# Performance work log

Measured on AMD Instinct MI355X. Metric: run time of the kernel, lower is better.

Reference implementation:

```python
"""Conditioned hybrid decoder trunk: 4 layers of a causal hybrid stack.

Even layers: one combined input projection feeds two parallel head groups,
  A = LongNet-style dilated sliding-window attention, mixture of (window, dilation)
      pairs (128,1), (512,4), (2048,16), merged by softmax denominators, and
  B = Griffin RG-LRU recurrent branch (width-4 causal depthwise conv, block-diagonal
      gates, gated linear recurrence) multiplied by a GeLU gate branch.
  Outputs are concatenated and mapped by one output projection.
Odd layers: one combined input projection feeds
  C = sliding-window (128) grouped-query attention with learned per-head sinks,
      computed in banded 128-query blocks, and
  D = S5-style complex-diagonal MIMO state-space layer (ZOH, associative scan) + GLU.
  Outputs are concatenated and mapped by one output projection.
Every layer: RMSNorm pre-norm + adaLN shift/scale/gate from conditioning c for both the
mixer and the gated ConvFFN channel mixer (causal depthwise conv width 3). Final RMSNorm.

Inputs:  x (BATCH, SEQ, D_MODEL) f32, c (BATCH, D_MODEL) f32, positions (BATCH, SEQ) int32,
         plus all parameters (see setup_inputs).
Output:  (BATCH, SEQ, D_MODEL).
"""
import math
import jax, jax.numpy as jnp
from jax import lax

D_MODEL = 2048
BATCH = 4
SEQ = 2048
DEPTH = 4

N_EVEN = (DEPTH + 1) // 2
N_ODD = DEPTH // 2
BLOCK = 128
ROPE_THETA = 10000.0
NORM_EPS = 1e-6

A_HEAD_DIM = 128
A_HEADS = D_MODEL // 2 // A_HEAD_DIM
A_WIDTH = A_HEADS * A_HEAD_DIM
A_PATTERNS = ((128, 1), (512, 4), (2048, 16))
B_WIDTH = D_MODEL // 2
B_BLOCKS = 8
B_BLOCK_DIM = B_WIDTH // B_BLOCKS
B_CONV = 4
LRU_C = 8.0
EVEN_IN = 3 * A_WIDTH + 2 * B_WIDTH
EVEN_MIX = A_WIDTH + B_WIDTH

C_HEAD_DIM = 64
C_HEADS = D_MODEL // 2 // C_HEAD_DIM
C_KV_HEADS = C_HEADS // 8
C_GROUP = C_HEADS // C_KV_HEADS
C_WIDTH = C_HEADS * C_HEAD_DIM
C_KV_WIDTH = C_KV_HEADS * C_HEAD_DIM
C_WINDOW = 128
D_WIDTH = D_MODEL // 2
D_GROUP_DIM = 16
D_GROUPS = D_WIDTH // D_GROUP_DIM
D_STATE = 64
ODD_IN = C_WIDTH + 2 * C_KV_WIDTH + D_WIDTH
ODD_MIX = C_WIDTH + D_WIDTH

D_FF = ((8 * D_MODEL // 3 + 127) // 128) * 128
FFN_CONV = 3


F32 = jnp.float32


def rmsnorm(x, g):
    x32 = x.astype(F32)
    y = x32 * lax.rsqrt(jnp.mean(x32 * x32, axis=-1, keepdims=True) + NORM_EPS)
    return (y * g.astype(F32)).astype(x.dtype)


def modulate(h, shift, scale):
    return (h.astype(F32) * (1.0 + scale[:, None]) + shift[:, None]).astype(h.dtype)


def rope(x, positions):
    half = x.shape[-1] // 2
    inv = ROPE_THETA ** (-jnp.arange(half, dtype=F32) / half)
    ang = positions.astype(F32)[..., None] * inv
    cos, sin = jnp.cos(ang)[:, :, None, :], jnp.sin(ang)[:, :, None, :]
    x1, x2 = x[..., :half].astype(F32), x[..., half:].astype(F32)
    return jnp.concatenate([x1 * cos - x2 * sin, x2 * cos + x1 * sin], axis=-1)


def causal_dwconv(x, w, b):
    k, s = w.shape[0], x.shape[1]
    xp = jnp.pad(x, ((0, 0), (k - 1, 0), (0, 0)))
    out = b
    for i in range(k):
        out = out + w[i] * xp[:, i:i + s]
    return out


def linear_scan(a, b):
    def combine(l, r):
        al, bl = l
        ar, br = r
        return ar * al, ar * bl + br
    _, h = lax.associative_scan(combine, (a, b), axis=1)
    return h


def banded_window_attention(q, k, v, max_dist):
    '''Causal window softmax attention in banded query blocks.
    q: (N, R, L, Dh) (R query heads share one k/v head), k, v: (N, L, Dh).
    Query t attends keys t-max_dist .. t. Returns normalised output (N, R, L, Dh)
    and log-sum-exp of the scores (N, R, L).'''
    n, r, l, dh = q.shape
    blk = min(BLOCK, l)
    nb = l // blk
    pad = -(-max_dist // blk) * blk
    span = pad + blk
    kp = jnp.pad(k.astype(F32), ((0, 0), (pad, 0), (0, 0)))
    vp = jnp.pad(v.astype(F32), ((0, 0), (pad, 0), (0, 0)))
    idx = jnp.arange(nb)[:, None] * blk + jnp.arange(span)[None, :]
    kb, vb = kp[:, idx], vp[:, idx]
    qb = q.astype(F32).reshape(n, r, nb, blk, dh)
    s = jnp.einsum('nrbqd,nbkd->nrbqk', qb, kb) * (dh ** -0.5)
    qi = jnp.arange(blk)[:, None]
    kj = jnp.arange(span)[None, :]
    dist = qi + pad - kj
    kpos = jnp.arange(nb)[:, None, None] * blk + kj[None] - pad
    valid = (dist >= 0) & (dist <= max_dist) & (kpos >= 0)
    s = jnp.where(valid, s, -jnp.inf)
    m = jnp.max(s, axis=-1, keepdims=True)
    p = jnp.exp(s - m)
    den = jnp.sum(p, axis=-1)
    o = jnp.einsum('nrbqk,nbkd->nrbqd', p, vb) / den[..., None]
    lse = m[..., 0] + jnp.log(den)
    return o.reshape(n, r, l, dh), lse.reshape(n, r, l)


def dilated_window_attention(q, k, v):
    b, s, h, dh = q.shape
    outs, lses = [], []
    for window, dil in A_PATTERNS:
        l = s // dil
        def to_sub(t):
            return t.reshape(b, l, dil, h, dh).transpose(0, 2, 3, 1, 4).reshape(b * dil * h, l, dh)
        o, lse = banded_window_attention(to_sub(q)[:, None], to_sub(k), to_sub(v), window // dil)
        outs.append(o.reshape(b, dil, h, l, dh).transpose(0, 3, 1, 2, 4).reshape(b, s, h, dh))
        lses.append(lse.reshape(b, dil, h, l).transpose(0, 3, 1, 2).reshape(b, s, h))
    w = jax.nn.softmax(jnp.stack(lses, axis=0), axis=0)
    return jnp.einsum('pbsh,pbshd->bshd', w, jnp.stack(outs, axis=0))


def rg_lru(xb, conv_w, conv_b, ga_w, ga_b, gx_w, gx_b, lam):
    b, s, _ = xb.shape
    xc = causal_dwconv(xb.astype(F32), conv_w.astype(F32), conv_b.astype(F32))
    xh = xc.reshape(b, s, B_BLOCKS, B_BLOCK_DIM)
    r = jax.nn.sigmoid(jnp.einsum('bshi,hij->bshj', xh, ga_w.astype(F32)).reshape(b, s, B_WIDTH) + ga_b.astype(F32))
    i = jax.nn.sigmoid(jnp.einsum('bshi,hij->bshj', xh, gx_w.astype(F32)).reshape(b, s, B_WIDTH) + gx_b.astype(F32))
    log_a = -LRU_C * r * jax.nn.softplus(-lam.astype(F32))
    a = jnp.exp(log_a)
    mult = jnp.sqrt(-jnp.expm1(2.0 * log_a))
    return linear_scan(a, mult * (i * xc))


def sink_window_attention(q, k, v, sinks):
    b, s, _, dh = q.shape
    qg = q.reshape(b, s, C_KV_HEADS, C_GROUP, dh).transpose(0, 2, 3, 1, 4).reshape(b * C_KV_HEADS, C_GROUP, s, dh)
    kg = k.transpose(0, 2, 1, 3).reshape(b * C_KV_HEADS, s, dh)
    vg = v.transpose(0, 2, 1, 3).reshape(b * C_KV_HEADS, s, dh)
    o, lse = banded_window_attention(qg, kg, vg, C_WINDOW - 1)
    sink = sinks.astype(F32).reshape(1, C_KV_HEADS, C_GROUP, 1)
    keep = jax.nn.sigmoid(lse.reshape(b, C_KV_HEADS, C_GROUP, s) - sink)
    o = o.reshape(b, C_KV_HEADS, C_GROUP, s, dh) * keep[..., None]
    return o.transpose(0, 3, 1, 2, 4).reshape(b, s, C_WIDTH)


def s5_ssm(u, a_re, a_im, b_re, b_im, c_re, c_im, d_skip, log_dt, glu_w, glu_b):
    b, s, _ = u.shape
    u32 = u.astype(F32).reshape(b, s, D_GROUPS, D_GROUP_DIM)
    lam = lax.complex(a_re.astype(F32), a_im.astype(F32))
    dt = jnp.exp(log_dt.astype(F32))[:, None]
    a_bar = jnp.exp(lam * dt)
    b_mat = lax.complex(b_re.astype(F32), b_im.astype(F32))
    b_bar = ((a_bar - 1.0) / lam)[..., None] * b_mat
    bu = jnp.einsum('bsgc,gpc->bsgp', u32.astype(jnp.complex64), b_bar)
    state = linear_scan(jnp.broadcast_to(a_bar, bu.shape), bu)
    c_mat = lax.complex(c_re.astype(F32), c_im.astype(F32))
    y = jnp.einsum('bsgp,gcp->bsgc', state, c_mat).real + d_skip.astype(F32).reshape(D_GROUPS, D_GROUP_DIM) * u32
    z = jax.nn.gelu(y.reshape(b, s, D_WIDTH))
    return z * jax.nn.sigmoid(z @ glu_w.astype(F32) + glu_b.astype(F32))


def even_mixer(h, positions, w_in, conv_w, conv_b, ga_w, ga_b, gx_w, gx_b, lam, w_out):
    b, s, _ = h.shape
    proj = h @ w_in
    q, k, v, xb, yb = jnp.split(proj, [A_WIDTH, 2 * A_WIDTH, 3 * A_WIDTH, 3 * A_WIDTH + B_WIDTH], axis=-1)
    q = rope(q.reshape(b, s, A_HEADS, A_HEAD_DIM), positions)
    k = rope(k.reshape(b, s, A_HEADS, A_HEAD_DIM), positions)
    attn = dilated_window_attention(q, k, v.reshape(b, s, A_HEADS, A_HEAD_DIM)).reshape(b, s, A_WIDTH)
    lru = rg_lru(xb, conv_w, conv_b, ga_w, ga_b, gx_w, gx_b, lam) * jax.nn.gelu(yb.astype(F32))
    return jnp.concatenate([attn, lru], axis=-1).astype(h.dtype) @ w_out


def odd_mixer(h, positions, w_in, sinks, a_re, a_im, b_re, b_im, c_re, c_im, d_skip, log_dt, glu_w, glu_b, w_out):
    b, s, _ = h.shape
    proj = h @ w_in
    q, k, v, u = jnp.split(proj, [C_WIDTH, C_WIDTH + C_KV_WIDTH, C_WIDTH + 2 * C_KV_WIDTH], axis=-1)
    q = rope(q.reshape(b, s, C_HEADS, C_HEAD_DIM), positions)
    k = rope(k.reshape(b, s, C_KV_HEADS, C_HEAD_DIM), positions)
    attn = sink_window_attention(q, k, v.reshape(b, s, C_KV_HEADS, C_HEAD_DIM), sinks)
    ssm = s5_ssm(u, a_re, a_im, b_re, b_im, c_re, c_im, d_skip, log_dt, glu_w, glu_b)
    return jnp.concatenate([attn, ssm], axis=-1).astype(h.dtype) @ w_out


def conv_ffn(h, w_in, conv_w, conv_b, w_out):
    u = causal_dwconv((h @ w_in).astype(F32), conv_w.astype(F32), conv_b.astype(F32))
    g, v = jnp.split(u, 2, axis=-1)
    return (jax.nn.gelu(g) * v).astype(h.dtype) @ w_out


def setup_inputs(seed: int = 0) -> dict:
    key = jax.random.key(seed)
    ks = iter(jax.random.split(key, 48))

    def nrm(shape, scale):
        return scale * jax.random.normal(next(ks), shape, F32)

    def unif(shape, lo, hi):
        return jax.random.uniform(next(ks), shape, F32, lo, hi)

    x = nrm((BATCH, SEQ, D_MODEL), 1.0)
    c = nrm((BATCH, D_MODEL), 1.0)
    positions = (jax.random.randint(next(ks), (BATCH, 1), 0, 1024, dtype=jnp.int32)
                 + jnp.arange(SEQ, dtype=jnp.int32)[None, :])
    gate_offset = jnp.repeat(jnp.array([0.0, 0.0, 1.0, 0.0, 0.0, 1.0], F32), D_MODEL)
    ada_w = nrm((DEPTH, D_MODEL, 6 * D_MODEL), 0.1 * D_MODEL ** -0.5)
    ada_b = nrm((DEPTH, 6 * D_MODEL), 0.02) + gate_offset
    norm_mix = 1.0 + nrm((DEPTH, D_MODEL), 0.05)
    norm_ffn = 1.0 + nrm((DEPTH, D_MODEL), 0.05)
    norm_final = 1.0 + nrm((D_MODEL,), 0.05)

    ev_w_in = nrm((N_EVEN, D_MODEL, EVEN_IN), D_MODEL ** -0.5)
    ev_conv_w = nrm((N_EVEN, B_CONV, B_WIDTH), B_CONV ** -0.5)
    ev_conv_b = nrm((N_EVEN, B_WIDTH), 0.02)
    ev_gate_a_w = nrm((N_EVEN, B_BLOCKS, B_BLOCK_DIM, B_BLOCK_DIM), B_BLOCK_DIM ** -0.5)
    ev_gate_a_b = nrm((N_EVEN, B_WIDTH), 0.02)
    ev_gate_x_w = nrm((N_EVEN, B_BLOCKS, B_BLOCK_DIM, B_BLOCK_DIM), B_BLOCK_DIM ** -0.5)
    ev_gate_x_b = nrm((N_EVEN, B_WIDTH), 0.02)
    a_pow_c = unif((N_EVEN, B_WIDTH), 0.9, 0.999)
    a_base = a_pow_c ** (1.0 / LRU_C)
    ev_lambda = jnp.log(a_base) - jnp.log1p(-a_base)
    ev_w_out = nrm((N_EVEN, EVEN_MIX, D_MODEL), EVEN_MIX ** -0.5)

    od_w_in = nrm((N_ODD, D_MODEL, ODD_IN), D_MODEL ** -0.5)
    od_sinks = 3.0 + nrm((N_ODD, C_HEADS), 1.0)
    od_a_re = -0.5 + nrm((N_ODD, D_GROUPS, D_STATE), 0.01)
    od_a_im = math.pi * jnp.arange(D_STATE, dtype=F32) + nrm((N_ODD, D_GROUPS, D_STATE), 0.01)
    od_b_re = nrm((N_ODD, D_GROUPS, D_STATE, D_GROUP_DIM), (2.0 * D_GROUP_DIM) ** -0.5)
    od_b_im = nrm((N_ODD, D_GROUPS, D_STATE, D_GROUP_DIM), (2.0 * D_GROUP_DIM) ** -0.5)
    od_c_re = nrm((N_ODD, D_GROUPS, D_GROUP_DIM, D_STATE), (2.0 * D_STATE) ** -0.5)
    od_c_im = nrm((N_ODD, D_GROUPS, D_GROUP_DIM, D_STATE), (2.0 * D_STATE) ** -0.5)
    od_d = nrm((N_ODD, D_WIDTH), 0.5)
    od_log_dt = unif((N_ODD, D_GROUPS), math.log(1e-3), math.log(1e-1))
    od_glu_w = nrm((N_ODD, D_WIDTH, D_WIDTH), D_WIDTH ** -0.5)
    od_glu_b = nrm((N_ODD, D_WIDTH), 0.02)
    od_w_out = nrm((N_ODD, ODD_MIX, D_MODEL), ODD_MIX ** -0.5)

    ffn_w_in = nrm((DEPTH, D_MODEL, 2 * D_FF), D_MODEL ** -0.5)
    ffn_conv_w = nrm((DEPTH, FFN_CONV, 2 * D_FF), FFN_CONV ** -0.5)
    ffn_conv_b = nrm((DEPTH, 2 * D_FF), 0.02)
    ffn_w_out = nrm((DEPTH, D_FF, D_MODEL), D_FF ** -0.5)

    return {'x': x, 'c': c, 'positions': positions,
            'ada_w': ada_w, 'ada_b': ada_b, 'norm_mix': norm_mix, 'norm_ffn': norm_ffn, 'norm_final': norm_final,
            'ev_w_in': ev_w_in, 'ev_conv_w': ev_conv_w, 'ev_conv_b': ev_conv_b,
            'ev_gate_a_w': ev_gate_a_w, 'ev_gate_a_b': ev_gate_a_b, 'ev_gate_x_w': ev_gate_x_w, 'ev_gate_x_b': ev_gate_x_b,
            'ev_lambda': ev_lambda, 'ev_w_out': ev_w_out,
            'od_w_in': od_w_in, 'od_sinks': od_sinks, 'od_a_re': od_a_re, 'od_a_im': od_a_im,
            'od_b_re': od_b_re, 'od_b_im': od_b_im, 'od_c_re': od_c_re, 'od_c_im': od_c_im,
            'od_d': od_d, 'od_log_dt': od_log_dt, 'od_glu_w': od_glu_w, 'od_glu_b': od_glu_b, 'od_w_out': od_w_out,
            'ffn_w_in': ffn_w_in, 'ffn_conv_w': ffn_conv_w, 'ffn_conv_b': ffn_conv_b, 'ffn_w_out': ffn_w_out}


def reference(x, c, positions, ada_w, ada_b, norm_mix, norm_ffn, norm_final,
              ev_w_in, ev_conv_w, ev_conv_b, ev_gate_a_w, ev_gate_a_b, ev_gate_x_w, ev_gate_x_b, ev_lambda, ev_w_out,
              od_w_in, od_sinks, od_a_re, od_a_im, od_b_re, od_b_im, od_c_re, od_c_im, od_d, od_log_dt,
              od_glu_w, od_glu_b, od_w_out,
              ffn_w_in, ffn_conv_w, ffn_conv_b, ffn_w_out):
    cond = jax.nn.silu(c.astype(F32))
    for layer in range(DEPTH):
        mod = cond @ ada_w[layer].astype(F32) + ada_b[layer].astype(F32)
        sh1, sc1, g1, sh2, sc2, g2 = jnp.split(mod, 6, axis=-1)
        h = modulate(rmsnorm(x, norm_mix[layer]), sh1, sc1)
        if layer % 2 == 0:
            e = layer // 2
            y = even_mixer(h, positions, ev_w_in[e], ev_conv_w[e], ev_conv_b[e], ev_gate_a_w[e], ev_gate_a_b[e],
                           ev_gate_x_w[e], ev_gate_x_b[e], ev_lambda[e], ev_w_out[e])
        else:
            o = layer // 2
            y = odd_mixer(h, positions, od_w_in[o], od_sinks[o], od_a_re[o], od_a_im[o], od_b_re[o], od_b_im[o],
                          od_c_re[o], od_c_im[o], od_d[o], od_log_dt[o], od_glu_w[o], od_glu_b[o], od_w_out[o])
        x = x + (g1[:, None] * y.astype(F32)).astype(x.dtype)
        h = modulate(rmsnorm(x, norm_ffn[layer]), sh2, sc2)
        f = conv_ffn(h, ffn_w_in[layer], ffn_conv_w[layer], ffn_conv_b[layer], ffn_w_out[layer])
        x = x + (g2[:, None] * f.astype(F32)).astype(x.dtype)
    return rmsnorm(x, norm_final)
```

## Files before the change

kernel.hip:

```cpp
#include <hip/hip_runtime.h>
#include <cstdio>
#include <cstdint>
namespace pg8 {
#define PG8_LAS __attribute__((address_space(3)))
typedef unsigned short bf16_t;
typedef short bf16x8 __attribute__((ext_vector_type(8)));
typedef float f32x4 __attribute__((ext_vector_type(4)));
typedef unsigned u32x4 __attribute__((ext_vector_type(4)));
typedef unsigned u32x2 __attribute__((ext_vector_type(2)));
constexpr int BM = 256, BK = 64, HALF = 128, HTB = HALF * BK * 2  , STAGE_BYTES = 8 * HTB, NXCD = 8, WGM = 8;

__host__ __device__ __forceinline__ int lds_byte(int r, int c) { const int st = (r >> 4) * 2 + (c >> 5), rr = r & 15, cc = c & 31, ob = rr * 64 + cc * 2; return st * 1024 + (ob ^ (((ob >> 9) & 1) << 5)); }
__host__ __device__ __forceinline__ void stage_rc(int b, int& R, int& C) { const int st = b / 1024, sb = b % 1024, swz = sb ^ (((sb >> 9) & 1) << 5); R = (st >> 1) * 16 + swz / 64; C = (st & 1) * 32 + (swz % 64) / 2; }
__host__ __device__ __forceinline__ int perm32(int rho) { const int n = rho >> 4, i = rho & 15; return 8 * (i >> 2) + 4 * n + (i & 3); }

struct Unit { int pm, pn; };
struct Gemm { const bf16_t* A; const bf16_t* Bt; int M, N, K; };

struct StaticOrder {
    int nM, nN, nwg, G, c;
    __host__ __device__ void init(int M, int N, int G_, int c_) { nM = M / BM; nN = N / BM; nwg = nM * nN; G = G_; c = c_; }
    __host__ __device__ bool next(int i, Unit& u) const {
        const long L = (long)i * G + c; if (L >= nwg) return false;
        int wgid = (int)L; { const int q = nwg / NXCD, r = nwg % NXCD, xcd = wgid % NXCD, off = wgid / NXCD; wgid = (xcd < r ? xcd * (q + 1) : r * (q + 1) + (xcd - r) * q) + off; }
        const int nig = WGM * nN, gid = wgid / nig, fm = gid * WGM, gsz = (nM - fm) < WGM ? (nM - fm) : WGM;
        u.pm = fm + ((wgid % nig) % gsz); u.pn = (wgid % nig) / gsz; return true;
    }
    __device__ __forceinline__ void a_ready(const Unit&) const {}
    __device__ __forceinline__ void done(const Unit&) const {}
};

__device__ __forceinline__ unsigned cvt_pk_bf16(float lo, float hi) { unsigned r; asm volatile("v_cvt_pk_bf16_f32 %0, %1, %2" : "=v"(r) : "v"(lo), "v"(hi)); return r; }
__device__ __forceinline__ u32x4 pack8(const f32x4 a, const f32x4 b) { u32x4 w; w.x = cvt_pk_bf16(a[0], a[1]); w.y = cvt_pk_bf16(a[2], a[3]); w.z = cvt_pk_bf16(b[0], b[1]); w.w = cvt_pk_bf16(b[2], b[3]); return w; }
__device__ __forceinline__ float bf_lo(unsigned w) { return __uint_as_float(w << 16); }
__device__ __forceinline__ float bf_hi(unsigned w) { return __uint_as_float(w & 0xffff0000u); }
__device__ __forceinline__ float gelu_tanh(float x) {
    const float u = x * (0.7978845608f + 0.0356774081f * x * x);
    const float e = __builtin_amdgcn_exp2f(-2.885390082f * u);
    return x * __builtin_amdgcn_rcpf(1.0f + e);
}
__device__ __forceinline__ f32x4 gelu4(const f32x4 v) { return (f32x4){gelu_tanh(v[0]), gelu_tanh(v[1]), gelu_tanh(v[2]), gelu_tanh(v[3])}; }
__device__ __forceinline__ float sigmoidf_fast(float x) { return __builtin_amdgcn_rcpf(1.0f + __builtin_amdgcn_exp2f(-1.4426950409f * x)); }

struct EpiStore {
    static constexpr bool PERM = true, AFTER_DRAIN = false;
    bf16_t* O; int ldc;
    __device__ __forceinline__ void operator()(const f32x4 (&acc)[2][2][4][2], const Unit& u, int wr, int wc, int fr, int fq) const {
        const int row0 = u.pm * BM + wr * 64 + fr, col0 = u.pn * BM + wc * 32 + 8 * fq;
#pragma unroll
        for (int ai = 0; ai < 2; ++ai)
#pragma unroll
            for (int m = 0; m < 4; ++m) { bf16_t* rowp = O + (size_t)(row0 + ai * HALF + m * 16) * ldc + col0;
#pragma unroll
                for (int bj = 0; bj < 2; ++bj) *(u32x4*)(rowp + bj * HALF) = pack8(acc[ai][bj][m][0], acc[ai][bj][m][1]); }
    }
};

struct EpiEvenIn {
    static constexpr bool PERM = true, AFTER_DRAIN = false;
    bf16_t *Q; const float *cosT, *sinT; float qscale;
    __device__ __forceinline__ void operator()(const f32x4 (&acc)[2][2][4][2], const Unit& u, int wr, int wc, int fr, int fq) const {
        const int row0 = u.pm * BM + wr * 64 + fr;
        if (u.pn < 8) {
            bf16_t* dst = Q + (size_t)(u.pn >> 2) * (8u << 20); const float sc = (u.pn < 4) ? qscale : 1.0f;
            const int head = (u.pn & 3) * 2 + (wc >> 1), i0 = (wc & 1) * 32 + 8 * fq;
#pragma unroll
            for (int ai = 0; ai < 2; ++ai)
#pragma unroll
                for (int m = 0; m < 4; ++m) { const int row = row0 + ai * HALF + m * 16;
                    const f32x4 c0 = *(const f32x4*)(cosT + (size_t)row * 64 + i0), c1 = *(const f32x4*)(cosT + (size_t)row * 64 + i0 + 4);
                    const f32x4 s0 = *(const f32x4*)(sinT + (size_t)row * 64 + i0), s1 = *(const f32x4*)(sinT + (size_t)row * 64 + i0 + 4);
                    const f32x4 a0 = acc[ai][0][m][0], a1 = acc[ai][0][m][1], b0 = acc[ai][1][m][0], b1 = acc[ai][1][m][1];
                    const f32x4 o10 = (a0 * c0 - b0 * s0) * sc, o11 = (a1 * c1 - b1 * s1) * sc, o20 = (b0 * c0 + a0 * s0) * sc, o21 = (b1 * c1 + a1 * s1) * sc;
                    bf16_t* rp = dst + (size_t)row * 1024 + head * 128 + i0;
                    *(u32x4*)(rp) = pack8(o10, o11); *(u32x4*)(rp + 64) = pack8(o20, o21); }
        } else {
            const int sel = (u.pn - 8) >> 2; bf16_t* dst = Q + (size_t)(u.pn >> 2) * (8u << 20); const int col0 = (u.pn & 3) * 256 + wc * 32 + 8 * fq;
#pragma unroll
            for (int ai = 0; ai < 2; ++ai)
#pragma unroll
                for (int m = 0; m < 4; ++m) { bf16_t* rowp = dst + (size_t)(row0 + ai * HALF + m * 16) * 1024 + col0;
#pragma unroll
                    for (int bj = 0; bj < 2; ++bj) { f32x4 v0 = acc[ai][bj][m][0], v1 = acc[ai][bj][m][1];
                        if (sel == 2) { v0 = gelu4(v0); v1 = gelu4(v1); }
                        *(u32x4*)(rowp + bj * HALF) = pack8(v0, v1); } }
        }
    }
};

struct EpiOddIn {
    static constexpr bool PERM = true, AFTER_DRAIN = false;
    bf16_t *Q, *K, *V, *U; const float *cosT, *sinT; float qscale;
    __device__ __forceinline__ void operator()(const f32x4 (&acc)[2][2][4][2], const Unit& u, int wr, int wc, int fr, int fq) const {
        const int row0 = u.pm * BM + wr * 64 + fr;
        if (u.pn < 4 || (u.pn == 4 && wc < 2)) {
            const bool isq = u.pn < 4; const float sc = isq ? qscale : 1.0f;
            bf16_t* dst = isq ? Q + (u.pn * 4 + wc) * 64 : K + wc * 64; const int pitch = isq ? 1024 : 128;
#pragma unroll
            for (int ai = 0; ai < 2; ++ai)
#pragma unroll
                for (int m = 0; m < 4; ++m) { const int row = row0 + ai * HALF + m * 16;
                    const f32x4 c0 = *(const f32x4*)(cosT + (size_t)row * 32 + 8 * fq), c1 = *(const f32x4*)(cosT + (size_t)row * 32 + 8 * fq + 4);
                    const f32x4 s0 = *(const f32x4*)(sinT + (size_t)row * 32 + 8 * fq), s1 = *(const f32x4*)(sinT + (size_t)row * 32 + 8 * fq + 4);
                    const f32x4 a0 = acc[ai][0][m][0], a1 = acc[ai][0][m][1], b0 = acc[ai][1][m][0], b1 = acc[ai][1][m][1];
                    const f32x4 o10 = (a0 * c0 - b0 * s0) * sc, o11 = (a1 * c1 - b1 * s1) * sc, o20 = (b0 * c0 + a0 * s0) * sc, o21 = (b1 * c1 + a1 * s1) * sc;
                    bf16_t* rp = dst + (size_t)row * pitch + 8 * fq;
                    *(u32x4*)(rp) = pack8(o10, o11); *(u32x4*)(rp + 32) = pack8(o20, o21); }
        } else if (u.pn == 4) {
#pragma unroll
            for (int ai = 0; ai < 2; ++ai)
#pragma unroll
                for (int m = 0; m < 4; ++m) { bf16_t* rowp = V + (size_t)(row0 + ai * HALF + m * 16) * 128 + (wc - 2) * 32 + 8 * fq;
#pragma unroll
                    for (int bj = 0; bj < 2; ++bj) *(u32x4*)(rowp + bj * 64) = pack8(acc[ai][bj][m][0], acc[ai][bj][m][1]); }
        } else {
            const int col0 = (u.pn - 5) * 256 + wc * 32 + 8 * fq;
#pragma unroll
            for (int ai = 0; ai < 2; ++ai)
#pragma unroll
                for (int m = 0; m < 4; ++m) { bf16_t* rowp = U + (size_t)(row0 + ai * HALF + m * 16) * 1024 + col0;
#pragma unroll
                    for (int bj = 0; bj < 2; ++bj) *(u32x4*)(rowp + bj * HALF) = pack8(acc[ai][bj][m][0], acc[ai][bj][m][1]); }
        }
    }
};

struct EpiResid {
    static constexpr bool PERM = false, AFTER_DRAIN = false;
    const float* base; float* out; const float* gate;
    __device__ __forceinline__ void operator()(const f32x4 (&acc)[2][2][4][2], const Unit& u, int wr, int wc, int fr, int fq) const {
        const int row0 = u.pm * BM + wr * 64 + fr, col0 = u.pn * BM + wc * 32 + 4 * fq; const float* gp = gate + (size_t)(u.pm >> 3) * 12288 + col0;
        f32x4 gv[2][2];
#pragma unroll
        for (int bj = 0; bj < 2; ++bj)
#pragma unroll
            for (int n = 0; n < 2; ++n) gv[bj][n] = *(const f32x4*)(gp + bj * HALF + n * 16);
#pragma unroll
        for (int ai = 0; ai < 2; ++ai)
#pragma unroll
            for (int m = 0; m < 4; ++m) { const size_t off = (size_t)(row0 + ai * HALF + m * 16) * 2048 + col0;
#pragma unroll
                for (int bj = 0; bj < 2; ++bj)
#pragma unroll
                    for (int n = 0; n < 2; ++n) { const f32x4 bs = *(const f32x4*)(base + off + bj * HALF + n * 16); *(f32x4*)(out + off + bj * HALF + n * 16) = bs + gv[bj][n] * acc[ai][bj][m][n]; } }
    }
};

struct EpiGlu {
    static constexpr bool PERM = true, AFTER_DRAIN = false;
    const bf16_t* Z; bf16_t* MIX; const float* gb;
    __device__ __forceinline__ void operator()(const f32x4 (&acc)[2][2][4][2], const Unit& u, int wr, int wc, int fr, int fq) const {
        const int row0 = u.pm * BM + wr * 64 + fr, col0 = u.pn * BM + wc * 32 + 8 * fq;
        f32x4 bv[2][2];
#pragma unroll
        for (int bj = 0; bj < 2; ++bj)
#pragma unroll
            for (int n = 0; n < 2; ++n) bv[bj][n] = *(const f32x4*)(gb + col0 + bj * HALF + 4 * n);
#pragma unroll
        for (int ai = 0; ai < 2; ++ai)
#pragma unroll
            for (int m = 0; m < 4; ++m) { const size_t row = (size_t)(row0 + ai * HALF + m * 16);
#pragma unroll
                for (int bj = 0; bj < 2; ++bj) { const u32x4 zr = *(const u32x4*)(Z + row * 1024 + col0 + bj * HALF);
                    const f32x4 v0 = acc[ai][bj][m][0] + bv[bj][0], v1 = acc[ai][bj][m][1] + bv[bj][1];
                    const f32x4 z0 = (f32x4){bf_lo(zr.x), bf_hi(zr.x), bf_lo(zr.y), bf_hi(zr.y)}, z1 = (f32x4){bf_lo(zr.z), bf_hi(zr.z), bf_lo(zr.w), bf_hi(zr.w)};
                    const f32x4 o0 = (f32x4){z0[0] * sigmoidf_fast(v0[0]), z0[1] * sigmoidf_fast(v0[1]), z0[2] * sigmoidf_fast(v0[2]), z0[3] * sigmoidf_fast(v0[3])};
                    const f32x4 o1 = (f32x4){z1[0] * sigmoidf_fast(v1[0]), z1[1] * sigmoidf_fast(v1[1]), z1[2] * sigmoidf_fast(v1[2]), z1[3] * sigmoidf_fast(v1[3])};
                    *(u32x4*)(MIX + row * 2048 + 1024 + col0 + bj * HALF) = pack8(o0, o1); } }
    }
};

__device__ __forceinline__ float dpp_ror1(float v) { return __builtin_bit_cast(float, __builtin_amdgcn_update_dpp(0, __builtin_bit_cast(int, v), 0x121, 0xf, 0xf, false)); }
__device__ __forceinline__ float dpp_ror2(float v) { return __builtin_bit_cast(float, __builtin_amdgcn_update_dpp(0, __builtin_bit_cast(int, v), 0x122, 0xf, 0xf, false)); }
__device__ __forceinline__ float dpp_shr1(float old, float v) { return __builtin_bit_cast(float, __builtin_amdgcn_update_dpp(__builtin_bit_cast(int, old), __builtin_bit_cast(int, v), 0x111, 0xf, 0xf, false)); }
__device__ __forceinline__ float dpp_shr2(float old, float v) { return __builtin_bit_cast(float, __builtin_amdgcn_update_dpp(__builtin_bit_cast(int, old), __builtin_bit_cast(int, v), 0x112, 0xf, 0xf, false)); }
struct EpiFfnIn {
    static constexpr bool PERM = true, AFTER_DRAIN = false;
    bf16_t* ACT; float* halo_first; float* halo_last; const float* cw; const float* cb; PG8_LAS float* exch;
    __device__ __forceinline__ void operator()(const f32x4 (&acc)[2][2][4][2], const Unit& u, int wr, int wc, int fr, int fq) const {
        const int jj0 = wc * 32 + 8 * fq, jcol = u.pn * 128 + jj0;
        if (fr >= 14) { const int r2 = fr - 14;
#pragma unroll
            for (int bj = 0; bj < 2; ++bj)
#pragma unroll
                for (int n = 0; n < 2; ++n) {
                    *(PG8_LAS f32x4*)(exch + ((wr * 2 + r2) * 2 + bj) * 128 + jj0 + 4 * n) = acc[0][bj][3][n];
                    if (wr == 0) *(PG8_LAS f32x4*)(exch + ((2 * 2 + r2) * 2 + bj) * 128 + jj0 + 4 * n) = acc[1][bj][3][n];
                    else *(f32x4*)(halo_last + ((size_t)(u.pm * 2 + r2) * 2 + bj) * 5504 + jcol + 4 * n) = acc[1][bj][3][n];
                } }
        if (wr == 0 && fr < 2) {
#pragma unroll
            for (int bj = 0; bj < 2; ++bj)
#pragma unroll
                for (int n = 0; n < 2; ++n) *(f32x4*)(halo_first + ((size_t)(u.pm * 2 + fr) * 2 + bj) * 5504 + jcol + 4 * n) = acc[0][bj][0][n]; }
        asm volatile("s_waitcnt lgkmcnt(0)" ::: "memory"); __builtin_amdgcn_s_barrier(); asm volatile("" ::: "memory");
        const bool seq_start = (u.pm & 7) == 0;
#pragma unroll
        for (int n = 0; n < 2; ++n) {
            f32x4 w0[2], w1[2], w2[2], bb[2];
#pragma unroll
            for (int bj = 0; bj < 2; ++bj) { const int col = bj * 5504 + jcol + 4 * n;
                w0[bj] = *(const f32x4*)(cw + col); w1[bj] = *(const f32x4*)(cw + 11008 + col); w2[bj] = *(const f32x4*)(cw + 22016 + col); bb[bj] = *(const f32x4*)(cb + col); }
#pragma unroll
            for (int ai = 0; ai < 2; ++ai) {
                f32x4 prev[2];
                const int slot = 2 * ai + wr - 1;
#pragma unroll
                for (int bj = 0; bj < 2; ++bj) prev[bj] = (slot >= 0) ? *(const PG8_LAS f32x4*)(exch + ((slot * 2 + (fr & 1)) * 2 + bj) * 128 + jj0 + 4 * n) : (f32x4){0.f, 0.f, 0.f, 0.f};
#pragma unroll
                for (int m = 0; m < 4; ++m) {
                    f32x4 cv[2];
#pragma unroll
                    for (int bj = 0; bj < 2; ++bj) { const f32x4 cur = acc[ai][bj][m][n]; f32x4 o;
#pragma unroll
                        for (int q = 0; q < 4; ++q) { const float um1 = dpp_shr1(dpp_ror1(prev[bj][q]), cur[q]), um2 = dpp_shr2(dpp_ror2(prev[bj][q]), cur[q]);
                            o[q] = bb[bj][q] + w0[bj][q] * um2 + w1[bj][q] * um1 + w2[bj][q] * cur[q]; }
                        cv[bj] = o; prev[bj] = cur; }
                    const f32x4 o0 = gelu4(cv[0]) * cv[1];
                    const bool skip = (ai == 0 && m == 0) && wr == 0 && fr < 2 && !seq_start;
                    if (!skip) { u32x2 w; w.x = cvt_pk_bf16(o0[0], o0[1]); w.y = cvt_pk_bf16(o0[2], o0[3]); *(u32x2*)(ACT + (size_t)(u.pm * BM + ai * HALF + wr * 64 + m * 16 + fr) * 5504 + jcol + 4 * n) = w; }
                }
            }
        }
    }
};
template <class Epi, class Sched, bool ALIGN_EPI = false, bool SP2 = false>
__device__ __forceinline__ void gemm_phase(PG8_LAS unsigned char* lds, const Gemm g, const Sched& S, const Epi& E) {
    int tid = threadIdx.x; asm volatile("" : "+v"(tid));
    const int wid = __builtin_amdgcn_readfirstlane(tid >> 6), lane = tid & 63, wr = wid >> 2, wc = wid & 3, fr = lane & 15, fq = lane >> 4;
    const int K = g.K, nt = K / BK;
    unsigned voffA[2], voffB[2];
#pragma unroll
    for (int i = 0; i < 2; ++i) { int R, C; stage_rc(tid * 16 + i * 8192, R, C); const int Rb = Epi::PERM ? ((R & ~31) + perm32(R & 31)) : R;
        voffA[i] = (unsigned)(R * K + C) * 2u; voffB[i] = (unsigned)(Rb * K + C) * 2u; }
    const size_t kstep = (size_t)(BK * 2);
    const size_t hstep = (size_t)HALF * K * 2;
    const size_t tstep = 2 * hstep;
    const unsigned ldsw = (unsigned)wid * 1024u;
    const int aoff = lds_byte(wr * 64 + fr, fq * 8), boff = lds_byte(wc * 32 + fr, fq * 8);
#define PG8_SA(b, h) (((b) * 2 + (h)) * HTB)
#define PG8_SB(b, h) ((4 + (b) * 2 + (h)) * HTB)
#define PG8_STAGE(bufoff, gbase, voff) do { _Pragma("unroll") for (int _i = 0; _i < 2; ++_i) \
        __builtin_amdgcn_global_load_lds((const unsigned*)((const char*)(gbase) + (voff)[_i]), (PG8_LAS unsigned*)(lds + (bufoff) + ldsw + _i * 8192), 16, 0, 0); } while (0)
#define PG8_LDA(dst, b, h) do { _Pragma("unroll") for (int m = 0; m < 4; ++m) _Pragma("unroll") for (int k = 0; k < 2; ++k) dst[m][k] = *(const PG8_LAS bf16x8*)(lds + PG8_SA(b, h) + aoff + m * 2048 + k * 1024); } while (0)
#define PG8_LDB(dst, b, h) do { _Pragma("unroll") for (int n = 0; n < 2; ++n) _Pragma("unroll") for (int k = 0; k < 2; ++k) dst[n][k] = *(const PG8_LAS bf16x8*)(lds + PG8_SB(b, h) + boff + n * 2048 + k * 1024); } while (0)
#define PG8_MMA(ai, bj, At, Bt) do { __builtin_amdgcn_s_setprio(1); _Pragma("unroll") for (int m = 0; m < 4; ++m) _Pragma("unroll") for (int n = 0; n < 2; ++n) _Pragma("unroll") for (int k = 0; k < 2; ++k) \
        acc[ai][bj][m][n] = __builtin_amdgcn_mfma_f32_16x16x32_bf16(Bt[n][k], At[m][k], acc[ai][bj][m][n], 0, 0, 0); __builtin_amdgcn_s_setprio(0); } while (0)
#define PG8_WAIT_V(n) asm volatile("s_waitcnt vmcnt(" #n ")" ::: "memory")
#define PG8_WAIT_L(n) asm volatile("s_waitcnt lgkmcnt(" #n ")" ::: "memory")
#define PG8_BAR __builtin_amdgcn_s_barrier()
#define PG8_SCHED __builtin_amdgcn_sched_barrier(0)
    Unit cur, nxt; int ui = 0;
    if (!S.next(0, cur)) return;
    f32x4 acc[2][2][4][2];
#pragma unroll
    for (int a = 0; a < 2; ++a)
#pragma unroll
        for (int b = 0; b < 2; ++b)
#pragma unroll
            for (int m = 0; m < 4; ++m)
#pragma unroll
                for (int n = 0; n < 2; ++n) acc[a][b][m][n] = (f32x4){0.f, 0.f, 0.f, 0.f};
    bf16x8 At[4][2], B0[2][2], B1[2][2];
    const char* cA = (const char*)g.A + (size_t)cur.pm * tstep; const char* cB = (const char*)g.Bt + (size_t)cur.pn * tstep;
    S.a_ready(cur);
    if constexpr (SP2) {
        PG8_STAGE(PG8_SB(0, 0), cB, voffB); PG8_STAGE(PG8_SB(0, 1), cB + hstep, voffB); PG8_STAGE(PG8_SA(0, 0), cA, voffA); PG8_STAGE(PG8_SA(0, 1), cA + hstep, voffA);
        if (wr == 1) PG8_BAR;
        PG8_WAIT_V(2); PG8_BAR;
        PG8_STAGE(PG8_SB(1, 0), cB + kstep, voffB); PG8_STAGE(PG8_SA(1, 0), cA + kstep, voffA); PG8_STAGE(PG8_SB(1, 1), cB + hstep + kstep, voffB);
        PG8_WAIT_V(6); PG8_BAR;
    } else {
        PG8_STAGE(PG8_SB(0, 0), cB, voffB); PG8_STAGE(PG8_SA(0, 0), cA, voffA); PG8_STAGE(PG8_SB(0, 1), cB + hstep, voffB); PG8_STAGE(PG8_SA(0, 1), cA + hstep, voffA);
        if (wr == 1) PG8_BAR;
        PG8_WAIT_V(4); PG8_BAR;
        PG8_STAGE(PG8_SB(1, 0), cB + kstep, voffB); PG8_STAGE(PG8_SA(1, 0), cA + kstep, voffA); PG8_STAGE(PG8_SB(1, 1), cB + hstep + kstep, voffB);
        PG8_WAIT_V(6); PG8_BAR;
    }
    for (;;) {
        const bool has_next = S.next(ui + 1, nxt);
        const char* nA = has_next ? (const char*)g.A + (size_t)nxt.pm * tstep : cA; const char* nB = has_next ? (const char*)g.Bt + (size_t)nxt.pn * tstep : cB;
        for (int t = 0; t < nt; t += 2) {
            const bool last = (t == nt - 2);
            const char* a1 = cA + (size_t)(t + 1) * kstep;
            const char* a2 = last ? nA : cA + (size_t)(t + 2) * kstep; const char* b2 = last ? nB : cB + (size_t)(t + 2) * kstep;
            const char* a3 = a2 + kstep; const char* b3 = b2 + kstep;
            if (last && has_next) S.a_ready(nxt);
            if constexpr (SP2) {
            PG8_LDB(B0, 0, 0); PG8_LDB(B1, 0, 1); PG8_SCHED; PG8_LDA(At, 0, 0); PG8_STAGE(PG8_SA(1, 1), a1 + hstep, voffA);
            PG8_WAIT_V(8); PG8_WAIT_L(0); PG8_BAR; PG8_MMA(0, 0, At, B0); PG8_MMA(0, 1, At, B1); PG8_BAR; PG8_SCHED;
            PG8_LDA(At, 0, 1); PG8_STAGE(PG8_SB(0, 0), b2, voffB); PG8_STAGE(PG8_SB(0, 1), b2 + hstep, voffB); PG8_STAGE(PG8_SA(0, 0), a2, voffA);
            PG8_WAIT_V(8); PG8_WAIT_L(0); PG8_BAR; PG8_MMA(1, 0, At, B0); PG8_MMA(1, 1, At, B1); PG8_BAR; PG8_SCHED;
            PG8_LDB(B0, 1, 0); PG8_LDB(B1, 1, 1); PG8_SCHED; PG8_LDA(At, 1, 0); PG8_STAGE(PG8_SA(0, 1), a2 + hstep, voffA);
            PG8_WAIT_V(8); PG8_WAIT_L(0); PG8_BAR; PG8_MMA(0, 0, At, B0); PG8_MMA(0, 1, At, B1); PG8_BAR; PG8_SCHED;
            PG8_LDA(At, 1, 1); PG8_STAGE(PG8_SB(1, 0), b3, voffB); PG8_STAGE(PG8_SB(1, 1), b3 + hstep, voffB); PG8_STAGE(PG8_SA(1, 0), a3, voffA);
            PG8_WAIT_V(8); PG8_WAIT_L(0); PG8_BAR; PG8_MMA(1, 0, At, B0); PG8_MMA(1, 1, At, B1); PG8_BAR; PG8_SCHED;
            } else {
            PG8_LDB(B0, 0, 0); PG8_SCHED; PG8_LDA(At, 0, 0); PG8_STAGE(PG8_SA(1, 1), a1 + hstep, voffA);
            PG8_WAIT_L(8); PG8_BAR; PG8_WAIT_L(0); PG8_MMA(0, 0, At, B0); PG8_BAR; PG8_SCHED;
            PG8_LDB(B1, 0, 1); PG8_STAGE(PG8_SB(0, 0), b2, voffB);
            PG8_BAR; PG8_WAIT_L(0); PG8_MMA(0, 1, At, B1); PG8_BAR;
            PG8_LDA(At, 0, 1); PG8_STAGE(PG8_SA(0, 0), a2, voffA);
            PG8_BAR; PG8_WAIT_L(0); PG8_MMA(1, 0, At, B0); PG8_BAR; PG8_SCHED;
            PG8_STAGE(PG8_SB(0, 1), b2 + hstep, voffB);
            PG8_WAIT_V(6); PG8_BAR; PG8_MMA(1, 1, At, B1); PG8_BAR;
            PG8_LDB(B0, 1, 0); PG8_SCHED; PG8_LDA(At, 1, 0); PG8_STAGE(PG8_SA(0, 1), a2 + hstep, voffA);
            PG8_WAIT_L(8); PG8_BAR; PG8_WAIT_L(0); PG8_MMA(0, 0, At, B0); PG8_BAR; PG8_SCHED;
            PG8_LDB(B1, 1, 1); PG8_STAGE(PG8_SB(1, 0), b3, voffB);
            PG8_BAR; PG8_WAIT_L(0); PG8_MMA(0, 1, At, B1); PG8_BAR;
            PG8_LDA(At, 1, 1); PG8_STAGE(PG8_SA(1, 0), a3, voffA);
            PG8_BAR; PG8_WAIT_L(0); PG8_MMA(1, 0, At, B0); PG8_BAR; PG8_SCHED;
            PG8_STAGE(PG8_SB(1, 1), b3 + hstep, voffB);
            PG8_WAIT_V(6); PG8_BAR; PG8_MMA(1, 1, At, B1); PG8_BAR;
            }
        }
        if constexpr (ALIGN_EPI) { if (wr == 0) PG8_BAR; }
        if constexpr (!Epi::AFTER_DRAIN) { E(acc, cur, wr, wc, fr, fq); S.done(cur); }
        if (!has_next) break;
#pragma unroll
        for (int a = 0; a < 2; ++a)
#pragma unroll
            for (int b = 0; b < 2; ++b)
#pragma unroll
                for (int m = 0; m < 4; ++m)
#pragma unroll
                    for (int n = 0; n < 2; ++n) acc[a][b][m][n] = (f32x4){0.f, 0.f, 0.f, 0.f};
        cur = nxt; cA = nA; cB = nB; ++ui;
        if constexpr (ALIGN_EPI) { if (wr == 1) PG8_BAR; }
    }
    PG8_WAIT_V(0);
    if constexpr (!ALIGN_EPI) { if (wr == 0) PG8_BAR; }
    PG8_BAR;
    if constexpr (Epi::AFTER_DRAIN) { E.fused(acc, cur, wr, wc, fr, fq, lds, wid, lane); S.done(cur); }
#undef PG8_SA
#undef PG8_SB
#undef PG8_STAGE
#undef PG8_LDA
#undef PG8_LDB
#undef PG8_MMA
#undef PG8_WAIT_V
#undef PG8_WAIT_L
#undef PG8_BAR
#undef PG8_SCHED
}
}

constexpr int DM = 2048, NB = 4, SEQ = 2048, MT = NB * SEQ, NLAYER = 4;
constexpr int EVEN_IN = 5120, ODD_IN = 2304, DFF = 5504, DFF2 = 11008;
constexpr float LOG2E = 1.4426950408889634f;
constexpr float QSCALE_A = 0.08838834764831845f * LOG2E;
constexpr float QSCALE_C = 0.125f * LOG2E;
enum { I_X = 0, I_C, I_POS, I_ADA_W, I_ADA_B, I_NORM_MIX, I_NORM_FFN, I_NORM_FINAL,
       I_EV_W_IN, I_EV_CONV_W, I_EV_CONV_B, I_EV_GA_W, I_EV_GA_B, I_EV_GX_W, I_EV_GX_B, I_EV_LAMBDA, I_EV_W_OUT,
       I_OD_W_IN, I_OD_SINKS, I_OD_A_RE, I_OD_A_IM, I_OD_B_RE, I_OD_B_IM, I_OD_C_RE, I_OD_C_IM, I_OD_D, I_OD_LOG_DT, I_OD_GLU_W, I_OD_GLU_B, I_OD_W_OUT,
       I_FFN_W_IN, I_FFN_CONV_W, I_FFN_CONV_B, I_FFN_W_OUT, N_INPUTS };
constexpr size_t MiB = 1u << 20;
constexpr size_t WS_CTL = 0, CTL_ZERO_BYTES = MiB;
constexpr size_t WS_MOD = 1 * MiB;
constexpr size_t WS_COSA = 2 * MiB, WS_SINA = 4 * MiB, WS_COSC = 6 * MiB, WS_SINC = 7 * MiB;
constexpr size_t WS_S5T = 8 * MiB;
constexpr size_t WS_WGATE = 10 * MiB;
constexpr size_t WS_W_EVIN = 12 * MiB, WS_W_EVOUT = 52 * MiB, WS_W_ODIN = 68 * MiB, WS_W_ODOUT = 86 * MiB, WS_W_GLU = 102 * MiB, WS_W_FFIN = 106 * MiB, WS_W_FFOUT = 278 * MiB;
constexpr size_t WS_H = 364 * MiB, WS_MIX = 396 * MiB, WS_Q = 428 * MiB, WS_K = 444 * MiB, WS_V = 460 * MiB, WS_XB = 476 * MiB, WS_YB = 492 * MiB;
constexpr size_t WS_XC = 508 * MiB, WS_LA = 540 * MiB, WS_LB = 572 * MiB, WS_UFF = 604 * MiB, WS_ACT = 776 * MiB, WS_END = 862 * MiB;
constexpr size_t WS_HALO_F = 508 * MiB, WS_HALO_L = 512 * MiB;
constexpr int CW_BAR = 4096;
constexpr int RING_BYTES = 131072, LDSCTL_OFF = 143360, LDS_BYTES = 147456;

#define GAS __attribute__((address_space(1)))
#define LAS __attribute__((address_space(3)))
typedef unsigned short bf16;
typedef float f32x4 __attribute__((ext_vector_type(4)));
typedef float f32x2 __attribute__((ext_vector_type(2)));
typedef unsigned u32x4 __attribute__((ext_vector_type(4)));
typedef unsigned u32x2 __attribute__((ext_vector_type(2)));
#define LDS_WAIT() asm volatile("s_waitcnt lgkmcnt(0)" ::: "memory")
using pg8::cvt_pk_bf16; using pg8::bf_lo; using pg8::bf_hi; using pg8::gelu_tanh;
__device__ __forceinline__ float wave_sum(float v) {
#pragma unroll
    for (int o = 1; o < 64; o <<= 1) v += __shfl_xor(v, o);
    return v;
}
__device__ __forceinline__ unsigned short f2bf(float f) { return (unsigned short)(cvt_pk_bf16(f, 0.f) & 0xffffu); }
__device__ __forceinline__ float bf2f(unsigned short b) { return __uint_as_float(((unsigned)b) << 16); }

struct Params { const float* in[N_INPUTS]; float* out; unsigned char* ws; int lo, hi, li, pad; };
typedef const __attribute__((address_space(4))) Params* KP;
#define KPREF(P, kp0) KP kp_ = (kp0); asm volatile("" : "+s"(kp_)); const __attribute__((address_space(4))) Params& P = *kp_
#define PHASE_IDS() int tid = threadIdx.x; asm volatile("" : "+v"(tid)); const int lane = tid & 63, wave = __builtin_amdgcn_readfirstlane(tid >> 6); int bx = blockIdx.x; asm volatile("" : "+s"(bx)); const int G = gridDim.x; (void)lane; (void)wave; (void)G
#define XB_TMO      128
#define XB_XCNT(j)  (256  + 64 * (j))
#define XB_XSUB(j)  (1280 + 64 * (j))
#define XB_XGEN(j)  (2304 + 64 * (j))
#define XB_TOP      3328
#define XB_TOPGEN   3392
#define XCD_BAR_WORDS 3456
#define XB_SPIN_CAP (1u << 18)
#define LAS __attribute__((address_space(3)))

__device__ __forceinline__ unsigned xb_ld(unsigned* p)              { return __hip_atomic_load(p, __ATOMIC_RELAXED, __HIP_MEMORY_SCOPE_AGENT); }
__device__ __forceinline__ unsigned xb_add(unsigned* p, unsigned v) { return __hip_atomic_fetch_add(p, v, __ATOMIC_RELAXED, __HIP_MEMORY_SCOPE_AGENT); }
__device__ __forceinline__ unsigned xb_xcc_id() { return (unsigned)__builtin_amdgcn_s_getreg((3 << 11) | 20) & 0xFu; }
#define XB_SPIN(cond, bar) do { unsigned _sp = 0; while (cond) { __builtin_amdgcn_s_sleep(1); \
    if ((++_sp & 255u) == 0u) { if (xb_ld(&(bar)[XB_TMO])) break; if (_sp > XB_SPIN_CAP) { atomicAdd(&(bar)[XB_TMO], 1u); break; } } } } while (0)

struct XcdBarrier {
    unsigned* bar; unsigned x;
    volatile LAS unsigned* st;
};

__device__ __forceinline__ XcdBarrier xcd_barrier_post(unsigned* bar, volatile LAS unsigned* st) {
    XcdBarrier b; b.bar = bar; b.x = xb_xcc_id(); b.st = st;
    if (threadIdx.x == 0) (void)xb_add(&bar[XB_XCNT(b.x)], 1u);
    return b;
}
__device__ __forceinline__ void xcd_barrier_complete(unsigned* bar, unsigned x, unsigned& nloc, unsigned& nx) {
    const unsigned G = gridDim.x * gridDim.y * gridDim.z;
    unsigned sum, cnt, mine, sp = 0u;
    for (;;) {
        sum = 0u; cnt = 0u; mine = 0u;
#pragma unroll
        for (unsigned j = 0; j < 16; ++j) { const unsigned c = xb_ld(&bar[XB_XCNT(j)]); sum += c; cnt += (c > 0u) ? 1u : 0u; mine = (j == x) ? c : mine; }
        if (sum == G) break;
        __builtin_amdgcn_s_sleep(1);
        if ((++sp & 255u) == 0u) { if (xb_ld(&bar[XB_TMO])) break; if (sp > XB_SPIN_CAP) { atomicAdd(&bar[XB_TMO], 1u); break; } }
    }
    nloc = mine > 0u ? mine : 1u; nx = cnt > 0u ? cnt : 1u;
}

__device__ __forceinline__ void xcd_barrier(const XcdBarrier& b) {
    asm volatile("s_waitcnt vmcnt(0)" ::: "memory");
    __syncthreads();
    if (threadIdx.x == 0) {
        unsigned* bar = b.bar;
        __builtin_amdgcn_s_waitcnt(0);
        unsigned nloc = b.st[0], nx = b.st[1];
        if (nloc == 0u) { xcd_barrier_complete(bar, b.x, nloc, nx); b.st[0] = nloc; b.st[1] = nx; }
        const unsigned old = xb_add(&bar[XB_XSUB(b.x)], 1u);
        const unsigned gen = old / nloc;
        if (old + 1u == (gen + 1u) * nloc) {
            __builtin_amdgcn_fence(__ATOMIC_RELEASE, "agent");
            asm volatile("s_waitcnt vmcnt(0)" ::: "memory");
            const unsigned og = xb_add(&bar[XB_TOP], 1u);
            const unsigned tg = og / nx;
            if (og + 1u == (tg + 1u) * nx) xb_add(&bar[XB_TOPGEN], 1u);
            else XB_SPIN(xb_ld(&bar[XB_TOPGEN]) == tg, bar);
            __builtin_amdgcn_fence(__ATOMIC_ACQUIRE, "agent");
            xb_add(&bar[XB_XGEN(b.x)], 1u);
            asm volatile("s_waitcnt vmcnt(0)" ::: "memory");
        } else {
            XB_SPIN(xb_ld(&bar[XB_XGEN(b.x)]) == gen, bar);
            __builtin_amdgcn_fence(__ATOMIC_ACQUIRE, "agent");
            asm volatile("s_waitcnt vmcnt(0)" ::: "memory");
        }
    }
    __syncthreads();
}

__device__ __forceinline__ void phase_ada(KP kp0, LAS unsigned char* lds) { KPREF(P, kp0); PHASE_IDS();
    LAS float* cond = (LAS float*)lds;
    LAS float* part = (LAS float*)(lds + 32768);
    const float* c = P.in[I_C];
    for (int i = tid; i < NB * DM; i += 512) { const float v = c[i]; cond[i] = v / (1.0f + __expf(-v)); }
    __syncthreads();
    float* mod = (float*)(P.ws + WS_MOD);
    for (int item = bx; item < 192; item += G) {
        const int l = item / 48, ng = item % 48;
        const float* W = P.in[I_ADA_W] + (size_t)l * DM * 12288 + (size_t)(wave * 256) * 12288 + ng * 256 + lane * 4;
        f32x4 a0 = {0.f, 0.f, 0.f, 0.f}, a1 = a0, a2 = a0, a3 = a0;
#pragma unroll 8
        for (int k = 0; k < 256; ++k) {
            const f32x4 w = *(const f32x4*)(W + (size_t)k * 12288); const int kk = wave * 256 + k;
            a0 += cond[kk] * w; a1 += cond[2048 + kk] * w; a2 += cond[4096 + kk] * w; a3 += cond[6144 + kk] * w;
        }
        LAS float* pp = part + wave * 1024 + lane * 4;
        *(LAS f32x4*)(pp) = a0; *(LAS f32x4*)(pp + 256) = a1; *(LAS f32x4*)(pp + 512) = a2; *(LAS f32x4*)(pp + 768) = a3;
        __syncthreads();
        for (int o = tid; o < 1024; o += 512) {
            float s = 0.f;
#pragma unroll
            for (int w = 0; w < 8; ++w) s += part[w * 1024 + o];
            const int b = o >> 8, cc = o & 255;
            mod[(size_t)(l * 4 + b) * 12288 + ng * 256 + cc] = s + P.in[I_ADA_B][l * 12288 + ng * 256 + cc];
        }
        __syncthreads();
    }
}

__constant__ int TRJOBS[7][6] = {
    {I_EV_W_IN, 2048, 5120, 2, 1, 12}, {I_EV_W_OUT, 2048, 2048, 2, 0, 52}, {I_OD_W_IN, 2048, 2304, 2, 2, 68}, {I_OD_W_OUT, 2048, 2048, 2, 0, 86},
    {I_OD_GLU_W, 1024, 1024, 2, 0, 102}, {I_FFN_W_IN, 2048, 11008, 4, 3, 106}, {I_FFN_W_OUT, 5504, 2048, 4, 0, 278} };
__device__ __forceinline__ int cmap(int type, int n) {
    if (type == 1) { if (n >= 2048) return n; const int tile = n >> 8, j = n & 255, bj = j >> 7, jj = j & 127; return tile * 256 + (jj >> 6) * 128 + bj * 64 + (jj & 63); }
    if (type == 2) {
        if (n >= 1280) return n;
        if (n < 1024) { const int tile = n >> 8, j = n & 255, bj = j >> 7, jj = j & 127; return tile * 256 + (jj >> 5) * 64 + bj * 32 + (jj & 31); }
        const int j = n - 1024, bj = j >> 7, jj = j & 127; if (jj < 64) return 1024 + (jj >> 5) * 64 + bj * 32 + (jj & 31); return 1152 + bj * 64 + (jj - 64);
    }
    if (type == 3) { const int tile = n >> 8, j = n & 255; return (j >> 7) * 5504 + tile * 128 + (j & 127); }
    return n;
}
__device__ __forceinline__ void tr_item(const float* W, int K, int N, bf16* WT, int k0, int srcc0, int dstr0, LAS float* scr, int lane) {
#pragma unroll 8
    for (int i = 0; i < 32; ++i) { const int kk = 2 * i + (lane >> 5); scr[kk * 33 + (lane & 31)] = W[(size_t)(k0 + kk) * N + srcc0 + (lane & 31)]; }
    LDS_WAIT(); asm volatile("" ::: "memory");
    const int c = lane & 7;
#pragma unroll
    for (int j = 0; j < 4; ++j) { const int n = (lane >> 3) + 8 * j; const LAS float* s = scr + (8 * c) * 33 + n;
        u32x4 o; o.x = cvt_pk_bf16(s[0 * 33], s[1 * 33]); o.y = cvt_pk_bf16(s[2 * 33], s[3 * 33]); o.z = cvt_pk_bf16(s[4 * 33], s[5 * 33]); o.w = cvt_pk_bf16(s[6 * 33], s[7 * 33]);
        *(u32x4*)(WT + (size_t)(dstr0 + n) * K + k0 + 8 * c) = o; }
    LDS_WAIT(); asm volatile("" ::: "memory");
}
__device__ __forceinline__ void sincos_rev(double ang, float& s, float& c) {
    double rev = ang * 0.15915494309189535; rev -= floor(rev); const float fr = (float)rev;
    s = __builtin_amdgcn_sinf(fr); c = __builtin_amdgcn_cosf(fr);
}
__device__ __forceinline__ void phase_prep(KP kp0, LAS unsigned char* lds) { KPREF(P, kp0); PHASE_IDS();
    LAS float* scr = (LAS float*)(lds + wave * 16384);
    const int gw = bx * 8 + wave, NGW = G * 8;
    int total = 0;
#pragma unroll
    for (int q = 0; q < 7; ++q) total += TRJOBS[q][3] * (TRJOBS[q][1] / 64) * (TRJOBS[q][2] / 32);
    for (int it = gw; it < total; it += NGW) {
        int r = it, j = 0;
#pragma unroll
        for (int q = 0; q < 6; ++q) { const int cnt = TRJOBS[q][3] * (TRJOBS[q][1] / 64) * (TRJOBS[q][2] / 32); if (j == q && r >= cnt) { r -= cnt; j = q + 1; } }
        const int K = TRJOBS[j][1], N = TRJOBS[j][2], per = (K / 64) * (N / 32), li = r / per, rr = r % per, nblk = N / 32, kb = rr / nblk, nb = rr % nblk;
        const float* src = P.in[TRJOBS[j][0]] + (size_t)li * K * N;
        bf16* dst = (bf16*)(P.ws + (size_t)TRJOBS[j][5] * MiB) + (size_t)li * K * N;
        tr_item(src, K, N, dst, 64 * kb, cmap(TRJOBS[j][4], 32 * nb), 32 * nb, scr, lane);
    }
    for (int it = gw; it < 256; it += NGW) { const int mat = it >> 3, rr = it & 7, kb = rr >> 2, nb = rr & 3, gate = mat & 1, eb = mat >> 1;
        tr_item(P.in[gate ? I_EV_GX_W : I_EV_GA_W] + (size_t)eb * 16384, 128, 128, (bf16*)(P.ws + WS_WGATE) + ((size_t)eb * 256 + gate * 128) * 128, 64 * kb, 32 * nb, 32 * nb, scr, lane); }
    const int gt = bx * 512 + tid, NT = G * 512;
    const int* pos = (const int*)P.in[I_POS];
    float* cosA = (float*)(P.ws + WS_COSA); float* sinA = (float*)(P.ws + WS_SINA); float* cosC = (float*)(P.ws + WS_COSC); float* sinC = (float*)(P.ws + WS_SINC);
    for (int idx = gt; idx < MT * 64; idx += NT) { const int row = idx >> 6, i = idx & 63;
        const double inv = exp2(-(double)i * (13.287712379549449 / 64.0)); float s, c; sincos_rev((double)pos[row] * inv, s, c); cosA[idx] = c; sinA[idx] = s; }
    for (int idx = gt; idx < MT * 32; idx += NT) { const int row = idx >> 5, i = idx & 31;
        const double inv = exp2(-(double)i * (13.287712379549449 / 32.0)); float s, c; sincos_rev((double)pos[row] * inv, s, c); cosC[idx] = c; sinC[idx] = s; }
    for (int idx = gt; idx < 2 * 64 * 64; idx += NT) { const int o = idx >> 12, g = (idx >> 6) & 63;
        const float are = P.in[I_OD_A_RE][idx], aim = P.in[I_OD_A_IM][idx], dt = expf(P.in[I_OD_LOG_DT][o * 64 + g]);
        const float er = expf(are * dt); float s, c; sincos_rev((double)aim * (double)dt, s, c);
        const float abr = er * c, abi = er * s, xr = abr - 1.0f, xi = abi, den = 1.0f / (are * are + aim * aim);
        const float cr = (xr * are + xi * aim) * den, ci = (xi * are - xr * aim) * den;
        f32x2* abar = (f32x2*)(P.ws + WS_S5T + (size_t)o * MiB); f32x2* bbar = (f32x2*)(P.ws + WS_S5T + (size_t)o * MiB + 65536);
        abar[idx & 4095] = (f32x2){abr, abi};
#pragma unroll
        for (int cc = 0; cc < 16; ++cc) { const float br = P.in[I_OD_B_RE][(size_t)idx * 16 + cc], bi = P.in[I_OD_B_IM][(size_t)idx * 16 + cc];
            bbar[(size_t)(idx & 4095) * 16 + cc] = (f32x2){cr * br - ci * bi, cr * bi + ci * br}; }
    }
}

__device__ __forceinline__ void phase_norm(KP kp0, int l, int which) { KPREF(P, kp0); PHASE_IDS();
    const float* x = (l == 0 && which == 0) ? P.in[I_X] : P.out;
    const float* gwt = P.in[which ? I_NORM_FFN : I_NORM_MIX] + l * DM;
    const float* modl = (const float*)(P.ws + WS_MOD) + (size_t)l * 4 * 12288 + (which ? 3 * DM : 0);
    bf16* H = (bf16*)(P.ws + WS_H);
    const int gw = bx * 8 + wave, NGW = G * 8;
    for (int row = gw; row < MT; row += NGW) {
        const f32x4* xr = (const f32x4*)(x + (size_t)row * DM) + lane;
        f32x4 v[8]; float ss = 0.f;
#pragma unroll
        for (int j = 0; j < 8; ++j) { v[j] = xr[64 * j]; ss += (v[j][0] * v[j][0] + v[j][1] * v[j][1]) + (v[j][2] * v[j][2] + v[j][3] * v[j][3]); }
        const float rstd = rsqrtf(wave_sum(ss) * (1.0f / DM) + 1e-6f);
        const float* sh = modl + (size_t)(row >> 11) * 12288; const float* sc = sh + DM;
        u32x2* o8 = (u32x2*)(H + (size_t)row * DM) + lane;
#pragma unroll
        for (int j = 0; j < 8; ++j) { const int col = (lane + 64 * j) * 4;
            const f32x4 g4 = *(const f32x4*)(gwt + col), s4 = *(const f32x4*)(sc + col), h4 = *(const f32x4*)(sh + col);
            const f32x4 y = v[j] * rstd * g4 * (1.0f + s4) + h4;
            u32x2 w; w.x = cvt_pk_bf16(y[0], y[1]); w.y = cvt_pk_bf16(y[2], y[3]); o8[64 * j] = w; }
    }
}
__device__ __forceinline__ void phase_final(KP kp0) { KPREF(P, kp0); PHASE_IDS();
    const float* gwt = P.in[I_NORM_FINAL];
    const int gw = bx * 8 + wave, NGW = G * 8;
    for (int row = gw; row < MT; row += NGW) {
        f32x4* xr = (f32x4*)(P.out + (size_t)row * DM) + lane;
        f32x4 v[8]; float ss = 0.f;
#pragma unroll
        for (int j = 0; j < 8; ++j) { v[j] = xr[64 * j]; ss += (v[j][0] * v[j][0] + v[j][1] * v[j][1]) + (v[j][2] * v[j][2] + v[j][3] * v[j][3]); }
        const float rstd = rsqrtf(wave_sum(ss) * (1.0f / DM) + 1e-6f);
#pragma unroll
        for (int j = 0; j < 8; ++j) { const int col = (lane + 64 * j) * 4; xr[64 * j] = v[j] * rstd * *(const f32x4*)(gwt + col); }
    }
}

__device__ __forceinline__ void phase_attn_a_naive(KP kp0) { KPREF(P, kp0); PHASE_IDS();
    const bf16* Q = (const bf16*)(P.ws + WS_Q); const bf16* K = (const bf16*)(P.ws + WS_K); const bf16* V = (const bf16*)(P.ws + WS_V); bf16* MIX = (bf16*)(P.ws + WS_MIX);
    const int gw = bx * 8 + wave, NGW = G * 8;
    for (int task = gw; task < MT * 8; task += NGW) {
        const int h = task & 7, row = task >> 3, b = row >> 11, t = row & 2047;
        const unsigned qw = *(const unsigned*)(Q + (size_t)row * 1024 + h * 128 + 2 * lane); const float q0 = bf_lo(qw), q1 = bf_hi(qw);
        float m = -INFINITY, l = 0.f, o0 = 0.f, o1 = 0.f;
        for (int pat = 0; pat < 3; ++pat) { const int dil = pat == 0 ? 1 : (pat == 1 ? 4 : 16);
            for (int j = 0; j <= 128; ++j) { const int tk = t - dil * j; if (tk < 0) break;
                const size_t kr = (size_t)(b * SEQ + tk) * 1024 + h * 128 + 2 * lane;
                const unsigned kw = *(const unsigned*)(K + kr), vw = *(const unsigned*)(V + kr);
                const float s = wave_sum(q0 * bf_lo(kw) + q1 * bf_hi(kw));
                const float mn = fmaxf(m, s), corr = exp2f(m - mn), p = exp2f(s - mn);
                l = l * corr + p; o0 = o0 * corr + p * bf_lo(vw); o1 = o1 * corr + p * bf_hi(vw); m = mn; } }
        const float inv = 1.0f / l;
        *(unsigned*)(MIX + (size_t)row * 2048 + h * 128 + 2 * lane) = cvt_pk_bf16(o0 * inv, o1 * inv);
    }
}
__device__ __forceinline__ void phase_attn_c_naive(KP kp0, int o_idx) { KPREF(P, kp0); PHASE_IDS();
    const bf16* Q = (const bf16*)(P.ws + WS_Q); const bf16* K = (const bf16*)(P.ws + WS_K); const bf16* V = (const bf16*)(P.ws + WS_V); bf16* MIX = (bf16*)(P.ws + WS_MIX);
    const int gw = bx * 8 + wave, NGW = G * 8;
    for (int task = gw; task < MT * 16; task += NGW) {
        const int h = task & 15, row = task >> 4, b = row >> 11, t = row & 2047, kvh = h >> 3;
        const float q = bf2f(Q[(size_t)row * 1024 + h * 64 + lane]);
        float m = -INFINITY, l = 0.f, o = 0.f;
        for (int tk = (t >= 127 ? t - 127 : 0); tk <= t; ++tk) {
            const size_t kr = (size_t)(b * SEQ + tk) * 128 + kvh * 64 + lane;
            const float s = wave_sum(q * bf2f(K[kr]));
            const float mn = fmaxf(m, s), corr = exp2f(m - mn), p = exp2f(s - mn);
            l = l * corr + p; o = o * corr + p * bf2f(V[kr]); m = mn; }
        const float sk = P.in[I_OD_SINKS][o_idx * 16 + h] * LOG2E;
        MIX[(size_t)row * 2048 + h * 64 + lane] = f2bf(o / (l + exp2f(sk - m)));
    }
}
__device__ __forceinline__ void phase_lru1_naive(KP kp0, int e) { KPREF(P, kp0); PHASE_IDS();
    const bf16* XB = (const bf16*)(P.ws + WS_XB); float* XC = (float*)(P.ws + WS_XC);
    const float* cw = P.in[I_EV_CONV_W] + (size_t)e * 4 * 1024; const float* cb = P.in[I_EV_CONV_B] + e * 1024;
    const int gt = bx * 512 + tid, NT = G * 512;
    for (int idx = gt; idx < MT * 1024; idx += NT) { const int row = idx >> 10, c = idx & 1023, t = row & 2047;
        float acc = cb[c];
#pragma unroll
        for (int i = 0; i < 4; ++i) { const int tt = t - 3 + i; if (tt >= 0) acc += cw[i * 1024 + c] * bf2f(XB[(size_t)(row - 3 + i) * 1024 + c]); }
        XC[idx] = acc; }
}
__device__ __forceinline__ void phase_lru2_naive(KP kp0, int e) { KPREF(P, kp0); PHASE_IDS();
    const float* XC = (const float*)(P.ws + WS_XC); float* LA = (float*)(P.ws + WS_LA); float* LB = (float*)(P.ws + WS_LB);
    const int gt = bx * 512 + tid, NT = G * 512;
    for (int idx = gt; idx < MT * 1024; idx += NT) { const int row = idx >> 10, c = idx & 1023, blk = c >> 7, j = c & 127;
        const float* xr = XC + (size_t)row * 1024 + blk * 128;
        const float* wa = P.in[I_EV_GA_W] + (size_t)((e * 8 + blk) * 128) * 128 + j; const float* wx = P.in[I_EV_GX_W] + (size_t)((e * 8 + blk) * 128) * 128 + j;
        float sa = P.in[I_EV_GA_B][e * 1024 + c], sx = P.in[I_EV_GX_B][e * 1024 + c];
#pragma unroll 8
        for (int i = 0; i < 128; ++i) { const float xv = xr[i]; sa += xv * wa[i * 128]; sx += xv * wx[i * 128]; }
        const float r = 1.0f / (1.0f + expf(-sa)), ig = 1.0f / (1.0f + expf(-sx));
        const float sp = log1pf(expf(-P.in[I_EV_LAMBDA][e * 1024 + c]));
        const float log_a = -8.0f * r * sp, a = expf(log_a), mult = sqrtf(-expm1f(2.0f * log_a));
        LA[idx] = a; LB[idx] = mult * ig * xr[j]; }
}
__device__ __forceinline__ void phase_lru3_naive(KP kp0) { KPREF(P, kp0); PHASE_IDS();
    const float* LA = (const float*)(P.ws + WS_LA); const float* LB = (const float*)(P.ws + WS_LB); const bf16* YB = (const bf16*)(P.ws + WS_YB); bf16* MIX = (bf16*)(P.ws + WS_MIX);
    if (wave != 0) return;
    for (int task = bx; task < 64; task += G) { const int b = task >> 4, c = (task & 15) * 64 + lane;
        float h = 0.f;
#pragma unroll 8
        for (int t = 0; t < SEQ; ++t) { const size_t idx = (size_t)(b * SEQ + t) * 1024 + c;
            h = LA[idx] * h + LB[idx];
            MIX[(size_t)(b * SEQ + t) * 2048 + 1024 + c] = f2bf(h * bf2f(YB[idx])); } }
}
__device__ __forceinline__ void phase_s5_naive(KP kp0, int o_idx) { KPREF(P, kp0); PHASE_IDS();
    const bf16* U = (const bf16*)(P.ws + WS_XB); bf16* Z = (bf16*)(P.ws + WS_YB);
    if (wave != 0) return;
    for (int bg = bx; bg < 256; bg += G) { const int b = bg >> 6, g = bg & 63;
        const f32x2 ab = ((const f32x2*)(P.ws + WS_S5T + (size_t)o_idx * MiB))[g * 64 + lane];
        const f32x2* bbp = (const f32x2*)(P.ws + WS_S5T + (size_t)o_idx * MiB + 65536) + (size_t)(g * 64 + lane) * 16;
        f32x2 bb[16]; float cre[16], cim[16], dsk[16];
#pragma unroll
        for (int c = 0; c < 16; ++c) { bb[c] = bbp[c];
            cre[c] = P.in[I_OD_C_RE][((size_t)(o_idx * 64 + g) * 16 + c) * 64 + lane]; cim[c] = P.in[I_OD_C_IM][((size_t)(o_idx * 64 + g) * 16 + c) * 64 + lane];
            dsk[c] = P.in[I_OD_D][o_idx * 1024 + g * 16 + c]; }
        float hr = 0.f, hi = 0.f;
        for (int t = 0; t < SEQ; ++t) { const size_t row = (size_t)(b * SEQ + t);
            const u32x4 u0 = *(const u32x4*)(U + row * 1024 + g * 16), u1 = *(const u32x4*)(U + row * 1024 + g * 16 + 8);
            float u[16] = {bf_lo(u0.x), bf_hi(u0.x), bf_lo(u0.y), bf_hi(u0.y), bf_lo(u0.z), bf_hi(u0.z), bf_lo(u0.w), bf_hi(u0.w),
                           bf_lo(u1.x), bf_hi(u1.x), bf_lo(u1.y), bf_hi(u1.y), bf_lo(u1.z), bf_hi(u1.z), bf_lo(u1.w), bf_hi(u1.w)};
            float bur = 0.f, bui = 0.f;
#pragma unroll
            for (int c = 0; c < 16; ++c) { bur += u[c] * bb[c][0]; bui += u[c] * bb[c][1]; }
            const float nr = ab[0] * hr - ab[1] * hi + bur, ni = ab[0] * hi + ab[1] * hr + bui; hr = nr; hi = ni;
            float zo = 0.f;
#pragma unroll
            for (int c = 0; c < 16; ++c) { const float y = wave_sum(hr * cre[c] - hi * cim[c]) + dsk[c] * u[c]; const float z = gelu_tanh(y); zo = (lane == c) ? z : zo; }
            if (lane < 16) Z[row * 1024 + g * 16 + lane] = f2bf(zo); }
    }
}
__device__ __forceinline__ void phase_ffn_fix(KP kp0, int l) { KPREF(P, kp0); PHASE_IDS();
    const float* hf = (const float*)(P.ws + WS_HALO_F); const float* hl = (const float*)(P.ws + WS_HALO_L); bf16* ACT = (bf16*)(P.ws + WS_ACT);
    const float* cw = P.in[I_FFN_CONV_W] + (size_t)l * 3 * DFF2; const float* cb = P.in[I_FFN_CONV_B] + (size_t)l * DFF2;
    const int gt = bx * 512 + tid, NT = G * 512;
    for (int idx = gt; idx < 32 * 2 * DFF; idx += NT) { const int j = idx % DFF, rr = (idx / DFF) & 1, pm = idx / (2 * DFF);
        if ((pm & 7) == 0) continue;
        float o[2];
#pragma unroll
        for (int bj = 0; bj < 2; ++bj) { const int col = bj * DFF + j;
            const float l0 = hl[((size_t)((pm - 1) * 2 + 0) * 2 + bj) * DFF + j], l1 = hl[((size_t)((pm - 1) * 2 + 1) * 2 + bj) * DFF + j];
            const float f0 = hf[((size_t)(pm * 2 + 0) * 2 + bj) * DFF + j], f1 = hf[((size_t)(pm * 2 + 1) * 2 + bj) * DFF + j];
            const float um2 = rr == 0 ? l0 : l1, um1 = rr == 0 ? l1 : f0, u0 = rr == 0 ? f0 : f1;
            o[bj] = cb[col] + cw[col] * um2 + cw[DFF2 + col] * um1 + cw[2 * DFF2 + col] * u0; }
        ACT[(size_t)(pm * 256 + rr) * DFF + j] = f2bf(gelu_tanh(o[0]) * o[1]); }
}

typedef short s16x4 __attribute__((ext_vector_type(4)));
typedef short bf16x8v __attribute__((ext_vector_type(8)));
typedef float f32x16 __attribute__((ext_vector_type(16)));
__device__ __forceinline__ unsigned offb(unsigned row, unsigned ch) { return 256u * row + 16u * (ch ^ (((row & 3u) << 2) | ((row >> 2) & 3u))); }
constexpr int ATT_TILE_BYTES = 64 * 256, ATT_BUF_BYTES = 2 * ATT_TILE_BYTES;
__device__ __forceinline__ bf16x8v cat8(const s16x4 a, const s16x4 b) { return (bf16x8v){a[0], a[1], a[2], a[3], b[0], b[1], b[2], b[3]}; }

template <int MODE>
__device__ __forceinline__ void phase_attn(KP kp0, LAS unsigned char* lds, int o_idx) { KPREF(P, kp0); PHASE_IDS();
    constexpr int NKS = MODE == 0 ? 8 : 4;
    constexpr int NDT = MODE == 0 ? 4 : 2;
    constexpr int NH = 1;
    const bf16* Q = (const bf16*)(P.ws + WS_Q); const bf16* K = (const bf16*)(P.ws + WS_K); const bf16* V = (const bf16*)(P.ws + WS_V); bf16* MIX = (bf16*)(P.ws + WS_MIX);
    const int r = lane & 31, hh = lane >> 5, q4 = (lane & 15) >> 2, p4 = lane & 3, blk = (lane >> 4) & 1;
    unsigned kaddr[NKS], vaddr[2][NDT];
    { const unsigned x = ((r & 3u) << 2) | ((r >> 2) & 3u);
#pragma unroll
      for (int s = 0; s < NKS; ++s) kaddr[s] = 256u * r + 16u * (((unsigned)(2 * s + hh)) ^ x);
#pragma unroll
      for (int t = 0; t < 2; ++t)
#pragma unroll
        for (int c = 0; c < NDT; ++c) { const unsigned row = 8u * t + 4u * hh + q4, ch = 4u * c + 2u * blk + (p4 >> 1);
            vaddr[t][c] = 256u * row + 16u * (ch ^ (((row & 3u) << 2) | ((row >> 2) & 3u))) + 8u * (p4 & 1); } }
    const int nunits = MODE == 0 ? 256 : 512;
    for (int unit = bx; unit < nunits; unit += G) {
        int b, head0, q0, kt0, kt1; size_t kvbase; int kvpitch; unsigned kx = 0u;
        if (MODE == 0) { const int qb = 7 - (unit >> 5), bh = unit & 31; b = bh >> 3; head0 = bh & 7; q0 = qb * 256; kt0 = 0; kt1 = qb * 4 + 3; kvbase = (size_t)b * SEQ * 1024 + head0 * 128; kvpitch = 1024; }
        else { b = unit >> 7; const int kvh = (unit >> 6) & 1; kx = 128u * kvh; q0 = (unit & 63) * 32; head0 = 8 * kvh + wave; kt0 = (q0 >= 127 ? q0 - 127 : 0) >> 6; kt1 = (q0 + 31) >> 6; kvbase = (size_t)b * SEQ * 128; kvpitch = 128; }
        const int qw0 = MODE == 0 ? q0 + 32 * wave : q0;
        const int tq = qw0 + r;
        const size_t qrow = (size_t)b * SEQ + tq;
        bf16x8v qf[NH][NKS];
#pragma unroll
        for (int hd = 0; hd < NH; ++hd)
#pragma unroll
            for (int s = 0; s < NKS; ++s) qf[hd][s] = *(const bf16x8v*)(Q + qrow * 1024 + (MODE == 0 ? head0 * 128 : (head0 + hd) * 64) + 16 * s + 8 * hh);
        f32x16 O[NH][NDT]; float m[NH], l[NH];
#pragma unroll
        for (int hd = 0; hd < NH; ++hd) { m[hd] = -1e30f; l[hd] = 0.f;
#pragma unroll
            for (int c = 0; c < NDT; ++c)
#pragma unroll
                for (int i = 0; i < 16; ++i) O[hd][c][i] = 0.f; }
        const int srow = tid >> 4, sch = tid & 15;
        const unsigned soff0 = offb(srow, sch), soff1 = offb(srow + 32, sch);
        u32x4 kreg[2], vreg[2];
        { const size_t g0 = kvbase + (size_t)(kt0 * 64 + srow) * kvpitch + sch * 8, g1 = g0 + (size_t)32 * kvpitch;
          kreg[0] = *(const u32x4*)(K + g0); kreg[1] = *(const u32x4*)(K + g1); vreg[0] = *(const u32x4*)(V + g0); vreg[1] = *(const u32x4*)(V + g1); }
        __syncthreads();
        *(LAS u32x4*)(lds + soff0) = kreg[0]; *(LAS u32x4*)(lds + soff1) = kreg[1];
        *(LAS u32x4*)(lds + ATT_TILE_BYTES + soff0) = vreg[0]; *(LAS u32x4*)(lds + ATT_TILE_BYTES + soff1) = vreg[1];
        __syncthreads();
        for (int kt = kt0; kt <= kt1; ++kt) {
            const int cur = (kt - kt0) & 1;
            LAS unsigned char* kb_ = lds + cur * ATT_BUF_BYTES; LAS unsigned char* vb_ = kb_ + ATT_TILE_BYTES;
            if (kt < kt1) { const size_t g0 = kvbase + (size_t)((kt + 1) * 64 + srow) * kvpitch + sch * 8, g1 = g0 + (size_t)32 * kvpitch;
                kreg[0] = *(const u32x4*)(K + g0); kreg[1] = *(const u32x4*)(K + g1); vreg[0] = *(const u32x4*)(V + g0); vreg[1] = *(const u32x4*)(V + g1); }
            if (64 * kt <= qw0 + 31) {
                const int dq = tq - 64 * kt - 4 * hh;
#pragma unroll
                for (int hd = 0; hd < NH; ++hd) {
                    f32x16 S[2];
#pragma unroll
                    for (int kb = 0; kb < 2; ++kb) {
#pragma unroll
                        for (int i = 0; i < 16; ++i) S[kb][i] = 0.f;
#pragma unroll
                        for (int s = 0; s < NKS; ++s) { const bf16x8v kf = *(const LAS bf16x8v*)(kb_ + (kaddr[s] ^ kx) + kb * 8192); S[kb] = __builtin_amdgcn_mfma_f32_32x32x16_bf16(kf, qf[hd][s], S[kb], 0, 0, 0); }
                    }
                    float w[2][16]; float tmax = -INFINITY;
#pragma unroll
                    for (int kb = 0; kb < 2; ++kb)
#pragma unroll
                        for (int i = 0; i < 16; ++i) { const int d = dq - (kb * 32 + (i & 3) + 8 * (i >> 2));
                            if (MODE == 0) { const int cnt = (d <= 128 ? 1 : 0) + (((d & 3) == 0 && d <= 512) ? 1 : 0) + ((d & 15) == 0 ? 1 : 0); w[kb][i] = (d >= 0) ? (float)cnt : 0.f; }
                            else w[kb][i] = (d >= 0 && d <= 127) ? 1.f : 0.f;
                            S[kb][i] = (w[kb][i] > 0.f) ? S[kb][i] : -INFINITY; tmax = fmaxf(tmax, S[kb][i]); }
                    tmax = fmaxf(tmax, __shfl_xor(tmax, 32));
                    const float mn = fmaxf(m[hd], tmax), corr = __builtin_amdgcn_exp2f(m[hd] - mn); m[hd] = mn;
                    float ps = 0.f;
#pragma unroll
                    for (int kb = 0; kb < 2; ++kb)
#pragma unroll
                        for (int i = 0; i < 16; ++i) { const float pv = w[kb][i] * __builtin_amdgcn_exp2f(S[kb][i] - mn); S[kb][i] = pv; ps += pv; }
                    l[hd] = l[hd] * corr + ps;
#pragma unroll
                    for (int c = 0; c < NDT; ++c)
#pragma unroll
                        for (int i = 0; i < 16; ++i) O[hd][c][i] *= corr;
#pragma unroll
                    for (int kb = 0; kb < 2; ++kb)
#pragma unroll
                        for (int s2 = 0; s2 < 2; ++s2) {
                            bf16x8v pf; { const unsigned a0 = cvt_pk_bf16(S[kb][8 * s2 + 0], S[kb][8 * s2 + 1]), a1 = cvt_pk_bf16(S[kb][8 * s2 + 2], S[kb][8 * s2 + 3]),
                                                         a2 = cvt_pk_bf16(S[kb][8 * s2 + 4], S[kb][8 * s2 + 5]), a3 = cvt_pk_bf16(S[kb][8 * s2 + 6], S[kb][8 * s2 + 7]);
                                pf = __builtin_bit_cast(bf16x8v, (u32x4){a0, a1, a2, a3}); }
#pragma unroll
                            for (int c = 0; c < NDT; ++c) {
                                const s16x4 v0 = __builtin_amdgcn_ds_read_tr16_b64_v4i16((LAS s16x4*)(vb_ + (vaddr[0][c] ^ kx) + 256 * (32 * kb + 16 * s2)));
                                const s16x4 v1 = __builtin_amdgcn_ds_read_tr16_b64_v4i16((LAS s16x4*)(vb_ + (vaddr[1][c] ^ kx) + 256 * (32 * kb + 16 * s2)));
                                O[hd][c] = __builtin_amdgcn_mfma_f32_32x32x16_bf16(cat8(v0, v1), pf, O[hd][c], 0, 0, 0); }
                        }
                }
            }
            if (kt < kt1) { LAS unsigned char* nb_ = lds + (cur ^ 1) * ATT_BUF_BYTES;
                *(LAS u32x4*)(nb_ + soff0) = kreg[0]; *(LAS u32x4*)(nb_ + soff1) = kreg[1];
                *(LAS u32x4*)(nb_ + ATT_TILE_BYTES + soff0) = vreg[0]; *(LAS u32x4*)(nb_ + ATT_TILE_BYTES + soff1) = vreg[1]; }
            __syncthreads();
        }
#pragma unroll
        for (int hd = 0; hd < NH; ++hd) {
            float lt = l[hd] + __shfl_xor(l[hd], 32);
            if (MODE == 1) lt += __builtin_amdgcn_exp2f(P.in[I_OD_SINKS][o_idx * 16 + head0 + hd] * LOG2E - m[hd]);
            const float inv = 1.0f / lt;
            bf16* orow = MIX + qrow * 2048 + (MODE == 0 ? head0 * 128 : (head0 + hd) * 64);
#pragma unroll
            for (int c = 0; c < NDT; ++c)
#pragma unroll
                for (int g4 = 0; g4 < 4; ++g4) { u32x2 o; o.x = cvt_pk_bf16(O[hd][c][4 * g4 + 0] * inv, O[hd][c][4 * g4 + 1] * inv); o.y = cvt_pk_bf16(O[hd][c][4 * g4 + 2] * inv, O[hd][c][4 * g4 + 3] * inv);
                    *(u32x2*)(orow + 32 * c + 8 * g4 + 4 * hh) = o; }
        }
    }
}

__device__ __forceinline__ void phase_s5(KP kp0, LAS unsigned char* lds, int o_idx) { KPREF(P, kp0); PHASE_IDS();
    const bf16* U = (const bf16*)(P.ws + WS_XB); bf16* Z = (bf16*)(P.ws + WS_YB);
    LAS unsigned char* uL = lds;
    LAS unsigned char* hL = lds + 65536 + wave * 8704;
    LAS float* eL = (LAS float*)(lds + 65536 + 8 * 8704);
    const int r = lane & 31, hh = lane >> 5;
    for (int bg = bx; bg < 256; bg += G) { const int b = bg >> 6, g = bg & 63;
        __syncthreads();
#pragma unroll
        for (int j = 0; j < 8; ++j) { const int n = tid + 512 * j, row = n >> 1, hf = n & 1;
            *(LAS u32x4*)(uL + row * 32 + hf * 16) = *(const u32x4*)(U + (size_t)(b * SEQ + row) * 1024 + g * 16 + hf * 8); }
        const f32x2 ab = ((const f32x2*)(P.ws + WS_S5T + (size_t)o_idx * MiB))[g * 64 + lane];
        const f32x2* bbp = (const f32x2*)(P.ws + WS_S5T + (size_t)o_idx * MiB + 65536) + (size_t)(g * 64 + lane) * 16;
        f32x2 bb[16];
#pragma unroll
        for (int c = 0; c < 16; ++c) bb[c] = bbp[c];
        __syncthreads();
        const int t0 = wave * 256;
        float hr = 0.f, hi = 0.f;
#define S5_STEP(t) { const u32x4 u0 = *(const LAS u32x4*)(uL + (t) * 32), u1 = *(const LAS u32x4*)(uL + (t) * 32 + 16); \
            const float uf[16] = {bf_lo(u0.x), bf_hi(u0.x), bf_lo(u0.y), bf_hi(u0.y), bf_lo(u0.z), bf_hi(u0.z), bf_lo(u0.w), bf_hi(u0.w), bf_lo(u1.x), bf_hi(u1.x), bf_lo(u1.y), bf_hi(u1.y), bf_lo(u1.z), bf_hi(u1.z), bf_lo(u1.w), bf_hi(u1.w)}; \
            float bur = 0.f, bui = 0.f; _Pragma("unroll") for (int c = 0; c < 16; ++c) { bur += uf[c] * bb[c][0]; bui += uf[c] * bb[c][1]; } \
            const float nr = ab[0] * hr - ab[1] * hi + bur, ni = ab[0] * hi + ab[1] * hr + bui; hr = nr; hi = ni; }
        for (int t = t0; t < t0 + 256; ++t) S5_STEP(t)
        eL[(wave * 64 + lane) * 2] = hr; eL[(wave * 64 + lane) * 2 + 1] = hi;
        float pr = ab[0], pi = ab[1];
#pragma unroll
        for (int q = 0; q < 8; ++q) { const float nr = pr * pr - pi * pi, ni = 2.f * pr * pi; pr = nr; pi = ni; }
        __syncthreads();
        hr = 0.f; hi = 0.f;
        for (int w = 0; w < wave; ++w) { const float er = eL[(w * 64 + lane) * 2], ei = eL[(w * 64 + lane) * 2 + 1]; const float nr = pr * hr - pi * hi + er, ni = pr * hi + pi * hr + ei; hr = nr; hi = ni; }
        bf16x8v cf[8];
#pragma unroll
        for (int s = 0; s < 8; ++s) { u32x4 w4 = {0u, 0u, 0u, 0u};
            if (r < 16) { const float* cp = P.in[s < 4 ? I_OD_C_RE : I_OD_C_IM] + ((size_t)(o_idx * 64 + g) * 16 + r) * 64 + 16 * (s & 3) + 8 * hh; const float sg = s < 4 ? 1.f : -1.f;
                const f32x4 c0 = *(const f32x4*)cp, c1 = *(const f32x4*)(cp + 4);
                w4.x = cvt_pk_bf16(sg * c0[0], sg * c0[1]); w4.y = cvt_pk_bf16(sg * c0[2], sg * c0[3]); w4.z = cvt_pk_bf16(sg * c1[0], sg * c1[1]); w4.w = cvt_pk_bf16(sg * c1[2], sg * c1[3]); }
            cf[s] = __builtin_bit_cast(bf16x8v, w4); }
        const float dsk = r < 16 ? P.in[I_OD_D][o_idx * 1024 + g * 16 + r] : 0.f;
        for (int tb = 0; tb < 8; ++tb) {
            for (int tt = 0; tt < 32; ++tt) { const int t = t0 + tb * 32 + tt; S5_STEP(t)
                *(LAS unsigned short*)(hL + tt * 272 + lane * 2) = f2bf(hr); *(LAS unsigned short*)(hL + tt * 272 + 128 + lane * 2) = f2bf(hi); }
            f32x16 Y;
#pragma unroll
            for (int i = 0; i < 16; ++i) Y[i] = 0.f;
#pragma unroll
            for (int s = 0; s < 8; ++s) { const bf16x8v af = *(const LAS bf16x8v*)(hL + r * 272 + 32 * s + 16 * hh); Y = __builtin_amdgcn_mfma_f32_32x32x16_bf16(af, cf[s], Y, 0, 0, 0); }
            if (r < 16) {
#pragma unroll
                for (int i = 0; i < 16; ++i) { const int t = t0 + tb * 32 + (i & 3) + 8 * (i >> 2) + 4 * hh;
                    const float uv = bf2f(*(const LAS unsigned short*)(uL + t * 32 + r * 2));
                    Z[(size_t)(b * SEQ + t) * 1024 + g * 16 + r] = f2bf(gelu_tanh(Y[i] + dsk * uv)); }
            }
        }
#undef S5_STEP
    }
}

__device__ __forceinline__ void phase_lru(KP kp0, LAS unsigned char* lds, int e) { KPREF(P, kp0); PHASE_IDS();
    const bf16* XB = (const bf16*)(P.ws + WS_XB); const bf16* YB = (const bf16*)(P.ws + WS_YB); bf16* MIX = (bf16*)(P.ws + WS_MIX);
    LAS unsigned char* xcL = lds;
    LAS float* aL = (LAS float*)(lds + 69632); LAS float* bL = (LAS float*)(lds + 86016);
    LAS float* sA = (LAS float*)(lds + 102400); LAS float* sB = (LAS float*)(lds + 104448);
    LAS float* carry = (LAS float*)(lds + 106496);
    const int c16 = lane & 15, kq = lane >> 4, cg = tid & 15, rg = tid >> 4;
    for (int item = bx; item < 256; item += G) { const int b = item >> 6, blk = (item >> 3) & 7, oct = item & 7, ch0 = blk * 128 + oct * 16;
        float cw[4][8], cb[8];
#pragma unroll
        for (int q = 0; q < 8; ++q) { cb[q] = P.in[I_EV_CONV_B][e * 1024 + blk * 128 + cg * 8 + q];
#pragma unroll
            for (int i = 0; i < 4; ++i) cw[i][q] = P.in[I_EV_CONV_W][(size_t)(e * 4 + i) * 1024 + blk * 128 + cg * 8 + q]; }
        bf16x8v bfr[4], bfi[4];
        { const bf16* wg = (const bf16*)(P.ws + WS_WGATE) + ((size_t)(e * 8 + blk) * 256 + oct * 16 + c16) * 128 + 8 * kq;
#pragma unroll
          for (int s = 0; s < 4; ++s) { bfr[s] = *(const bf16x8v*)(wg + 32 * s); bfi[s] = *(const bf16x8v*)(wg + 128 * 128 + 32 * s); } }
        const float gab = P.in[I_EV_GA_B][e * 1024 + ch0 + c16], gxb = P.in[I_EV_GX_B][e * 1024 + ch0 + c16];
        const float sp8 = -8.0f * log1pf(expf(-P.in[I_EV_LAMBDA][e * 1024 + ch0 + c16]));
        if (tid < 16) carry[tid] = 0.f;
        for (int tc = 0; tc < 8; ++tc) { const int t0 = tc * 256;
            __syncthreads();
            {
                u32x4 xin[11];
#pragma unroll
                for (int i = 0; i < 11; ++i) { const int tt = t0 + 8 * rg - 3 + i;
                    xin[i] = (tt >= 0) ? *(const u32x4*)(XB + (size_t)(b * SEQ + tt) * 1024 + blk * 128 + cg * 8) : (u32x4){0u, 0u, 0u, 0u}; }
#pragma unroll
                for (int j = 0; j < 8; ++j) { float o[8];
#pragma unroll
                    for (int q = 0; q < 8; ++q) o[q] = cb[q];
#pragma unroll
                    for (int i = 0; i < 4; ++i) { const u32x4 x = xin[j + i];
                        o[0] += cw[i][0] * bf_lo(x.x); o[1] += cw[i][1] * bf_hi(x.x); o[2] += cw[i][2] * bf_lo(x.y); o[3] += cw[i][3] * bf_hi(x.y);
                        o[4] += cw[i][4] * bf_lo(x.z); o[5] += cw[i][5] * bf_hi(x.z); o[6] += cw[i][6] * bf_lo(x.w); o[7] += cw[i][7] * bf_hi(x.w); }
                    u32x4 w; w.x = cvt_pk_bf16(o[0], o[1]); w.y = cvt_pk_bf16(o[2], o[3]); w.z = cvt_pk_bf16(o[4], o[5]); w.w = cvt_pk_bf16(o[6], o[7]);
                    *(LAS u32x4*)(xcL + (8 * rg + j) * 272 + cg * 16) = w; }
            }
            __syncthreads();
#pragma unroll
            for (int rb = 0; rb < 2; ++rb) { const int row0 = 32 * wave + 16 * rb;
                f32x4 accr = {0.f, 0.f, 0.f, 0.f}, acci = {0.f, 0.f, 0.f, 0.f};
#pragma unroll
                for (int s = 0; s < 4; ++s) { const bf16x8v af = *(const LAS bf16x8v*)(xcL + (row0 + c16) * 272 + 64 * s + 16 * kq);
                    accr = __builtin_amdgcn_mfma_f32_16x16x32_bf16(af, bfr[s], accr, 0, 0, 0); acci = __builtin_amdgcn_mfma_f32_16x16x32_bf16(af, bfi[s], acci, 0, 0, 0); }
#pragma unroll
                for (int i = 0; i < 4; ++i) { const int row = row0 + 4 * kq + i;
                    const float rr = 1.0f / (1.0f + __expf(-(accr[i] + gab))), ig = 1.0f / (1.0f + __expf(-(acci[i] + gxb)));
                    const float a = __expf(sp8 * rr), mult = sqrtf(fmaxf(1.0f - a * a, 0.f));
                    const float xv = bf2f(*(const LAS unsigned short*)(xcL + row * 272 + (oct * 16 + c16) * 2));
                    aL[row * 16 + c16] = a; bL[row * 16 + c16] = mult * ig * xv; }
            }
            __syncthreads();
            float av[8], bv[8], A = 1.f, B = 0.f;
#pragma unroll
            for (int i = 0; i < 8; ++i) { av[i] = aL[(8 * rg + i) * 16 + cg]; bv[i] = bL[(8 * rg + i) * 16 + cg]; B = av[i] * B + bv[i]; A *= av[i]; }
            sA[rg * 16 + cg] = A; sB[rg * 16 + cg] = B;
            __syncthreads();
            float h = carry[cg];
            for (int j = 0; j < rg; ++j) h = sA[j * 16 + cg] * h + sB[j * 16 + cg];
#pragma unroll
            for (int i = 0; i < 8; ++i) { h = av[i] * h + bv[i]; const size_t row = (size_t)(b * SEQ + t0 + 8 * rg + i);
                MIX[row * 2048 + 1024 + ch0 + cg] = f2bf(h * bf2f(YB[row * 1024 + ch0 + cg])); }
            __syncthreads();
            if (rg == 31) carry[cg] = h;
        }
    }
}

constexpr int N_PHASES = 2 + 11 * NLAYER + 1;
#ifndef NREP_G
#define NREP_G 1
#endif
#ifndef NREP_M
#define NREP_M 1
#endif
#ifndef NREP_E
#define NREP_E 1
#endif
#ifndef NREP_P
#define NREP_P 1
#endif
#ifndef MK_ONE_LAUNCH
#define MK_ONE_LAUNCH 1
#endif
__global__ void __launch_bounds__(512, 2) fwd(Params P) {
    extern __shared__ __attribute__((aligned(16))) unsigned char lds_raw[];
    LAS unsigned char* lds = (LAS unsigned char*)lds_raw;
    for (int u = threadIdx.x; u < (LDS_BYTES - LDSCTL_OFF) / 4; u += 512) ((LAS unsigned*)(lds + LDSCTL_OFF))[u] = 0u;
    __syncthreads();
    const KP kp = (KP)__builtin_amdgcn_kernarg_segment_ptr();
    const int ph_lo = kp->lo, ph_hi = kp->hi;
    unsigned* barw = (unsigned*)(kp->ws + WS_CTL) + CW_BAR + kp->li * XCD_BAR_WORDS;
    XcdBarrier bar; bar.bar = barw; bar.x = 0; bar.st = nullptr;
    if (ph_hi - ph_lo > 1) bar = xcd_barrier_post(barw, (volatile LAS unsigned*)(lds + LDSCTL_OFF + 64));
#define RUN(p) (ph_lo <= (p) && (p) < ph_hi)
#define SEAM(p) do { if (RUN(p) && RUN((p) + 1)) xcd_barrier(bar); } while (0)

    if (RUN(0)) for (int rep = 0; rep < NREP_P; ++rep) phase_ada(kp, lds);
    SEAM(0);
    if (RUN(1)) for (int rep = 0; rep < NREP_P; ++rep) phase_prep(kp, lds);
    SEAM(1);
    for (int l = 0; l < NLAYER; ++l) {
        const int pb = 2 + 11 * l, e = l >> 1; const bool odd = (l & 1) != 0;
        if (RUN(pb + 0)) for (int rep = 0; rep < NREP_E; ++rep) phase_norm(kp, l, 0);
        SEAM(pb + 0);
        if (RUN(pb + 1)) for (int rep = 0; rep < NREP_G; ++rep) { KPREF(P, kp); int bx = blockIdx.x; asm volatile("" : "+s"(bx)); const int G = gridDim.x; const bf16* H = (const bf16*)(P.ws + WS_H); bf16* Qb = (bf16*)(P.ws + WS_Q);
            if (!odd) { pg8::Gemm g{H, (const bf16*)(P.ws + WS_W_EVIN) + (size_t)e * EVEN_IN * DM, MT, EVEN_IN, DM}; pg8::StaticOrder S; S.init(MT, EVEN_IN, G, bx);
                pg8::EpiEvenIn E{Qb, (const float*)(P.ws + WS_COSA), (const float*)(P.ws + WS_SINA), QSCALE_A};
                pg8::gemm_phase<pg8::EpiEvenIn, pg8::StaticOrder, true, true>(lds, g, S, E); }
            else { pg8::Gemm g{H, (const bf16*)(P.ws + WS_W_ODIN) + (size_t)e * ODD_IN * DM, MT, ODD_IN, DM}; pg8::StaticOrder S; S.init(MT, ODD_IN, G, bx);
                pg8::EpiOddIn E{Qb, (bf16*)(P.ws + WS_K), (bf16*)(P.ws + WS_V), (bf16*)(P.ws + WS_XB), (const float*)(P.ws + WS_COSC), (const float*)(P.ws + WS_SINC), QSCALE_C};
                pg8::gemm_phase<pg8::EpiOddIn, pg8::StaticOrder, true, true>(lds, g, S, E); }
        }
        SEAM(pb + 1);
        if (RUN(pb + 2)) for (int rep = 0; rep < NREP_M; ++rep) { if (!odd) phase_attn<0>(kp, lds, 0); else phase_attn<1>(kp, lds, e); }
        if (RUN(pb + 3)) for (int rep = 0; rep < NREP_M; ++rep) { if (!odd) phase_lru(kp, lds, e); else phase_s5(kp, lds, e); }
        SEAM(pb + 3);
        if (RUN(pb + 4)) {
            if (odd) for (int rep = 0; rep < NREP_G; ++rep) { KPREF(P, kp); int bx = blockIdx.x; asm volatile("" : "+s"(bx)); const int G = gridDim.x; const bf16* YBb = (const bf16*)(P.ws + WS_YB); bf16* MIX = (bf16*)(P.ws + WS_MIX); pg8::Gemm g{YBb, (const bf16*)(P.ws + WS_W_GLU) + (size_t)e * 1024 * 1024, MT, 1024, 1024}; pg8::StaticOrder S; S.init(MT, 1024, G, bx);
                pg8::EpiGlu E{YBb, MIX, P.in[I_OD_GLU_B] + e * 1024};
                pg8::gemm_phase<pg8::EpiGlu, pg8::StaticOrder, true, true>(lds, g, S, E); }
        }
        if (odd) SEAM(pb + 4);
        if (RUN(pb + 6)) for (int rep = 0; rep < NREP_G; ++rep) { KPREF(P, kp); int bx = blockIdx.x; asm volatile("" : "+s"(bx)); const int G = gridDim.x; const bf16* MIX = (const bf16*)(P.ws + WS_MIX); const float* mod = (const float*)(P.ws + WS_MOD);
            const bf16* W = odd ? (const bf16*)(P.ws + WS_W_ODOUT) + (size_t)e * DM * DM : (const bf16*)(P.ws + WS_W_EVOUT) + (size_t)e * DM * DM;
            pg8::Gemm g{MIX, W, MT, DM, DM}; pg8::StaticOrder S; S.init(MT, DM, G, bx);
            pg8::EpiResid E{l == 0 ? P.in[I_X] : P.out, rep + 1 < NREP_G ? (float*)(P.ws + WS_XC) : P.out, mod + (size_t)l * 4 * 12288 + 2 * DM};
            pg8::gemm_phase<pg8::EpiResid, pg8::StaticOrder, true, true>(lds, g, S, E);
        }
        SEAM(pb + 6);
        if (RUN(pb + 7)) for (int rep = 0; rep < NREP_E; ++rep) phase_norm(kp, l, 1);
        SEAM(pb + 7);
        if (RUN(pb + 8)) for (int rep = 0; rep < NREP_G; ++rep) { KPREF(P, kp); int bx = blockIdx.x; asm volatile("" : "+s"(bx)); const int G = gridDim.x; const bf16* H = (const bf16*)(P.ws + WS_H);
            pg8::Gemm g{H, (const bf16*)(P.ws + WS_W_FFIN) + (size_t)l * DFF2 * DM, MT, DFF2, DM}; pg8::StaticOrder S; S.init(MT, DFF2, G, bx);
            pg8::EpiFfnIn E{(bf16*)(P.ws + WS_ACT), (float*)(P.ws + WS_HALO_F), (float*)(P.ws + WS_HALO_L), P.in[I_FFN_CONV_W] + (size_t)l * 3 * DFF2, P.in[I_FFN_CONV_B] + (size_t)l * DFF2, (LAS float*)(lds + RING_BYTES)};
            pg8::gemm_phase<pg8::EpiFfnIn, pg8::StaticOrder, true, true>(lds, g, S, E);
        }
        SEAM(pb + 8);
        if (RUN(pb + 9)) for (int rep = 0; rep < NREP_E; ++rep) phase_ffn_fix(kp, l);
        SEAM(pb + 9);
        if (RUN(pb + 10)) for (int rep = 0; rep < NREP_G; ++rep) { KPREF(P, kp); int bx = blockIdx.x; asm volatile("" : "+s"(bx)); const int G = gridDim.x; const bf16* ACT = (const bf16*)(P.ws + WS_ACT); const float* mod = (const float*)(P.ws + WS_MOD);
            pg8::Gemm g{ACT, (const bf16*)(P.ws + WS_W_FFOUT) + (size_t)l * DM * DFF, MT, DM, DFF}; pg8::StaticOrder S; S.init(MT, DM, G, bx);
            pg8::EpiResid E{P.out, rep + 1 < NREP_G ? (float*)(P.ws + WS_XC) : P.out, mod + (size_t)l * 4 * 12288 + 5 * DM};
            pg8::gemm_phase<pg8::EpiResid, pg8::StaticOrder, true, true>(lds, g, S, E);
        }
        SEAM(pb + 10);
    }
    if (RUN(N_PHASES - 1)) phase_final(kp);
#undef RUN
#undef SEAM
}

extern "C" void kernel_launch(void* const* d_in, const int* in_sizes, int n_in, void* d_out, int out_size, void* d_ws, size_t ws_size, hipStream_t stream) {
    static int grid = 0;
    if (grid == 0) {
        if (n_in != N_INPUTS || out_size != MT * DM || ws_size < WS_END) { fprintf(stderr, "kernel_launch: unexpected shapes: n_in %d out %d ws %zu (need %zu)\n", n_in, out_size, ws_size, (size_t)WS_END); grid = -1; return; }
        int dev = 0, cus = 0, per_cu = 0;
        if (hipGetDevice(&dev) != hipSuccess || hipDeviceGetAttribute(&cus, hipDeviceAttributeMultiprocessorCount, dev) != hipSuccess) { grid = -1; return; }
        if (hipFuncSetAttribute((const void*)fwd, hipFuncAttributeMaxDynamicSharedMemorySize, LDS_BYTES) != hipSuccess) { fprintf(stderr, "kernel_launch: hipFuncSetAttribute failed\n"); grid = -1; return; }
        if (hipOccupancyMaxActiveBlocksPerMultiprocessor(&per_cu, (const void*)fwd, 512, LDS_BYTES) != hipSuccess || per_cu < 1) fprintf(stderr, "kernel_launch: occupancy query says %d\n", per_cu);
        (void)hipGetLastError();
        grid = cus;
    }
    if (grid < 0) return;
    if (hipMemsetAsync((char*)d_ws + WS_CTL, 0, CTL_ZERO_BYTES, stream) != hipSuccess) return;
    Params p{};
    for (int i = 0; i < N_INPUTS; ++i) p.in[i] = (const float*)d_in[i];
    p.out = (float*)d_out; p.ws = (unsigned char*)d_ws; p.pad = 0;
#if MK_ONE_LAUNCH
    p.lo = 0; p.hi = N_PHASES; p.li = 0;
    hipLaunchKernelGGL(fwd, dim3(grid), dim3(512), LDS_BYTES, stream, p);
#else
    for (int ph = 0; ph < N_PHASES; ++ph) { p.lo = ph; p.hi = ph + 1; p.li = 0; hipLaunchKernelGGL(fwd, dim3(grid), dim3(512), LDS_BYTES, stream, p); }
#endif
    const hipError_t le = hipPeekAtLastError();
    if (le != hipSuccess) fprintf(stderr, "kernel_launch: launch failed: %s\n", hipGetErrorName(le));
}
```

Before: 4.328 ms.

## Fuse RMSNorm and adaLN modulation into GEMM epilogues, removing standalone norm phases

The residual-add GEMM epilogue now also writes the modulated, gain-scaled bf16 normalized input for the next GEMM and emits per-row partial sums of squares. The following input-projection GEMM then applies the per-row rsqrt (rebuilt from those partials into an LDS table) and a precomputed per-column shift vector folded through the weights. This lets the separate norm phases and their grid-wide barriers be dropped. The FFN conv fix-up phase is also folded into the start of the FFN-out GEMM, per row panel. It adds epilogue work, an LDS barrier per tile and a precomputed bias vector, and it assumes the shift/scale folding into the weights is numerically acceptable.

```diff
diff --git a/kernel.hip b/kernel.hip
--- a/kernel.hip
+++ b/kernel.hip
@@ -42,6 +42,15 @@
 __device__ __forceinline__ f32x4 gelu4(const f32x4 v) { return (f32x4){gelu_tanh(v[0]), gelu_tanh(v[1]), gelu_tanh(v[2]), gelu_tanh(v[3])}; }
 __device__ __forceinline__ float sigmoidf_fast(float x) { return __builtin_amdgcn_rcpf(1.0f + __builtin_amdgcn_exp2f(-1.4426950409f * x)); }
 
+__device__ __forceinline__ void build_rtab(const float* ssp, int row_base, PG8_LAS float* rtab, int wr, int wc, int fr, int fq) {
+    const int t = (wr * 4 + wc) * 64 + fq * 16 + fr, row = t >> 1, hf = t & 1; const float* p = ssp + (size_t)(row_base + row) * 32 + 16 * hf;
+    const f32x4 p0 = *(const f32x4*)p, p1 = *(const f32x4*)(p + 4), p2 = *(const f32x4*)(p + 8), p3 = *(const f32x4*)(p + 12);
+    float s = (((p0[0] + p0[1]) + (p0[2] + p0[3])) + ((p1[0] + p1[1]) + (p1[2] + p1[3]))) + (((p2[0] + p2[1]) + (p2[2] + p2[3])) + ((p3[0] + p3[1]) + (p3[2] + p3[3])));
+    s += __shfl_xor(s, 1);
+    if (hf == 0) rtab[row] = rsqrtf(s * (1.0f / 2048.0f) + 1e-6f);
+    asm volatile("s_waitcnt lgkmcnt(0)" ::: "memory"); __builtin_amdgcn_s_barrier(); asm volatile("" ::: "memory");
+}
+
 struct EpiStore {
     static constexpr bool PERM = true, AFTER_DRAIN = false;
     bf16_t* O; int ldc;
@@ -58,19 +67,25 @@
 
 struct EpiEvenIn {
     static constexpr bool PERM = true, AFTER_DRAIN = false;
-    bf16_t *Q; const float *cosT, *sinT; float qscale;
+    bf16_t *Q; const float *cosT, *sinT; float qscale; const float *ss, *cv; PG8_LAS float* rtab;
     __device__ __forceinline__ void operator()(const f32x4 (&acc)[2][2][4][2], const Unit& u, int wr, int wc, int fr, int fq) const {
         const int row0 = u.pm * BM + wr * 64 + fr;
+        build_rtab(ss, u.pm * BM, rtab, wr, wc, fr, fq);
+        f32x4 cv4[2][2];
+#pragma unroll
+        for (int bj = 0; bj < 2; ++bj)
+#pragma unroll
+            for (int n = 0; n < 2; ++n) cv4[bj][n] = *(const f32x4*)(cv + (size_t)(u.pm >> 3) * 5120 + u.pn * BM + bj * HALF + wc * 32 + 8 * fq + 4 * n);
         if (u.pn < 8) {
             bf16_t* dst = Q + (size_t)(u.pn >> 2) * (8u << 20); const float sc = (u.pn < 4) ? qscale : 1.0f;
             const int head = (u.pn & 3) * 2 + (wc >> 1), i0 = (wc & 1) * 32 + 8 * fq;
 #pragma unroll
             for (int ai = 0; ai < 2; ++ai)
 #pragma unroll
-                for (int m = 0; m < 4; ++m) { const int row = row0 + ai * HALF + m * 16;
+                for (int m = 0; m < 4; ++m) { const int row = row0 + ai * HALF + m * 16; const float rrm = rtab[wr * 64 + ai * HALF + m * 16 + fr];
                     const f32x4 c0 = *(const f32x4*)(cosT + (size_t)row * 64 + i0), c1 = *(const f32x4*)(cosT + (size_t)row * 64 + i0 + 4);
                     const f32x4 s0 = *(const f32x4*)(sinT + (size_t)row * 64 + i0), s1 = *(const f32x4*)(sinT + (size_t)row * 64 + i0 + 4);
-                    const f32x4 a0 = acc[ai][0][m][0], a1 = acc[ai][0][m][1], b0 = acc[ai][1][m][0], b1 = acc[ai][1][m][1];
+                    const f32x4 a0 = acc[ai][0][m][0] * rrm + cv4[0][0], a1 = acc[ai][0][m][1] * rrm + cv4[0][1], b0 = acc[ai][1][m][0] * rrm + cv4[1][0], b1 = acc[ai][1][m][1] * rrm + cv4[1][1];
                     const f32x4 o10 = (a0 * c0 - b0 * s0) * sc, o11 = (a1 * c1 - b1 * s1) * sc, o20 = (b0 * c0 + a0 * s0) * sc, o21 = (b1 * c1 + a1 * s1) * sc;
                     bf16_t* rp = dst + (size_t)row * 1024 + head * 128 + i0;
                     *(u32x4*)(rp) = pack8(o10, o11); *(u32x4*)(rp + 64) = pack8(o20, o21); }
@@ -79,9 +94,9 @@
 #pragma unroll
             for (int ai = 0; ai < 2; ++ai)
 #pragma unroll
-                for (int m = 0; m < 4; ++m) { bf16_t* rowp = dst + (size_t)(row0 + ai * HALF + m * 16) * 1024 + col0;
-#pragma unroll
-                    for (int bj = 0; bj < 2; ++bj) { f32x4 v0 = acc[ai][bj][m][0], v1 = acc[ai][bj][m][1];
+                for (int m = 0; m < 4; ++m) { bf16_t* rowp = dst + (size_t)(row0 + ai * HALF + m * 16) * 1024 + col0; const float rrm = rtab[wr * 64 + ai * HALF + m * 16 + fr];
+#pragma unroll
+                    for (int bj = 0; bj < 2; ++bj) { f32x4 v0 = acc[ai][bj][m][0] * rrm + cv4[bj][0], v1 = acc[ai][bj][m][1] * rrm + cv4[bj][1];
                         if (sel == 2) { v0 = gelu4(v0); v1 = gelu4(v1); }
                         *(u32x4*)(rowp + bj * HALF) = pack8(v0, v1); } }
         }
@@ -90,19 +105,25 @@
 
 struct EpiOddIn {
     static constexpr bool PERM = true, AFTER_DRAIN = false;
-    bf16_t *Q, *K, *V, *U; const float *cosT, *sinT; float qscale;
+    bf16_t *Q, *K, *V, *U; const float *cosT, *sinT; float qscale; const float *ss, *cv; PG8_LAS float* rtab;
     __device__ __forceinline__ void operator()(const f32x4 (&acc)[2][2][4][2], const Unit& u, int wr, int wc, int fr, int fq) const {
         const int row0 = u.pm * BM + wr * 64 + fr;
+        build_rtab(ss, u.pm * BM, rtab, wr, wc, fr, fq);
+        f32x4 cv4[2][2];
+#pragma unroll
+        for (int bj = 0; bj < 2; ++bj)
+#pragma unroll
+            for (int n = 0; n < 2; ++n) cv4[bj][n] = *(const f32x4*)(cv + (size_t)(u.pm >> 3) * 2304 + u.pn * BM + bj * HALF + wc * 32 + 8 * fq + 4 * n);
         if (u.pn < 4 || (u.pn == 4 && wc < 2)) {
             const bool isq = u.pn < 4; const float sc = isq ? qscale : 1.0f;
             bf16_t* dst = isq ? Q + (u.pn * 4 + wc) * 64 : K + wc * 64; const int pitch = isq ? 1024 : 128;
 #pragma unroll
             for (int ai = 0; ai < 2; ++ai)
 #pragma unroll
-                for (int m = 0; m < 4; ++m) { const int row = row0 + ai * HALF + m * 16;
+                for (int m = 0; m < 4; ++m) { const int row = row0 + ai * HALF + m * 16; const float rrm = rtab[wr * 64 + ai * HALF + m * 16 + fr];
                     const f32x4 c0 = *(const f32x4*)(cosT + (size_t)row * 32 + 8 * fq), c1 = *(const f32x4*)(cosT + (size_t)row * 32 + 8 * fq + 4);
                     const f32x4 s0 = *(const f32x4*)(sinT + (size_t)row * 32 + 8 * fq), s1 = *(const f32x4*)(sinT + (size_t)row * 32 + 8 * fq + 4);
-                    const f32x4 a0 = acc[ai][0][m][0], a1 = acc[ai][0][m][1], b0 = acc[ai][1][m][0], b1 = acc[ai][1][m][1];
+                    const f32x4 a0 = acc[ai][0][m][0] * rrm + cv4[0][0], a1 = acc[ai][0][m][1] * rrm + cv4[0][1], b0 = acc[ai][1][m][0] * rrm + cv4[1][0], b1 = acc[ai][1][m][1] * rrm + cv4[1][1];
                     const f32x4 o10 = (a0 * c0 - b0 * s0) * sc, o11 = (a1 * c1 - b1 * s1) * sc, o20 = (b0 * c0 + a0 * s0) * sc, o21 = (b1 * c1 + a1 * s1) * sc;
                     bf16_t* rp = dst + (size_t)row * pitch + 8 * fq;
                     *(u32x4*)(rp) = pack8(o10, o11); *(u32x4*)(rp + 32) = pack8(o20, o21); }
@@ -110,39 +131,44 @@
 #pragma unroll
             for (int ai = 0; ai < 2; ++ai)
 #pragma unroll
-                for (int m = 0; m < 4; ++m) { bf16_t* rowp = V + (size_t)(row0 + ai * HALF + m * 16) * 128 + (wc - 2) * 32 + 8 * fq;
-#pragma unroll
-                    for (int bj = 0; bj < 2; ++bj) *(u32x4*)(rowp + bj * 64) = pack8(acc[ai][bj][m][0], acc[ai][bj][m][1]); }
+                for (int m = 0; m < 4; ++m) { bf16_t* rowp = V + (size_t)(row0 + ai * HALF + m * 16) * 128 + (wc - 2) * 32 + 8 * fq; const float rrm = rtab[wr * 64 + ai * HALF + m * 16 + fr];
+#pragma unroll
+                    for (int bj = 0; bj < 2; ++bj) *(u32x4*)(rowp + bj * 64) = pack8(acc[ai][bj][m][0] * rrm + cv4[bj][0], acc[ai][bj][m][1] * rrm + cv4[bj][1]); }
         } else {
             const int col0 = (u.pn - 5) * 256 + wc * 32 + 8 * fq;
 #pragma unroll
             for (int ai = 0; ai < 2; ++ai)
 #pragma unroll
-                for (int m = 0; m < 4; ++m) { bf16_t* rowp = U + (size_t)(row0 + ai * HALF + m * 16) * 1024 + col0;
-#pragma unroll
-                    for (int bj = 0; bj < 2; ++bj) *(u32x4*)(rowp + bj * HALF) = pack8(acc[ai][bj][m][0], acc[ai][bj][m][1]); }
+                for (int m = 0; m < 4; ++m) { bf16_t* rowp = U + (size_t)(row0 + ai * HALF + m * 16) * 1024 + col0; const float rrm = rtab[wr * 64 + ai * HALF + m * 16 + fr];
+#pragma unroll
+                    for (int bj = 0; bj < 2; ++bj) *(u32x4*)(rowp + bj * HALF) = pack8(acc[ai][bj][m][0] * rrm + cv4[bj][0], acc[ai][bj][m][1] * rrm + cv4[bj][1]); }
         }
     }
 };
 
 struct EpiResid {
-    static constexpr bool PERM = false, AFTER_DRAIN = false;
-    const float* base; float* out; const float* gate;
+    static constexpr bool PERM = true, AFTER_DRAIN = false;
+    const float* base; float* out; const float* gate; bf16_t* Hn; const float* gn; const float* scn; float* ssn;
     __device__ __forceinline__ void operator()(const f32x4 (&acc)[2][2][4][2], const Unit& u, int wr, int wc, int fr, int fq) const {
-        const int row0 = u.pm * BM + wr * 64 + fr, col0 = u.pn * BM + wc * 32 + 4 * fq; const float* gp = gate + (size_t)(u.pm >> 3) * 12288 + col0;
-        f32x4 gv[2][2];
+        const int row0 = u.pm * BM + wr * 64 + fr, col0 = u.pn * BM + wc * 32 + 8 * fq; const float* gp = gate + (size_t)(u.pm >> 3) * 12288 + col0;
+        f32x4 gv[2][2], an[2][2];
 #pragma unroll
         for (int bj = 0; bj < 2; ++bj)
 #pragma unroll
-            for (int n = 0; n < 2; ++n) gv[bj][n] = *(const f32x4*)(gp + bj * HALF + n * 16);
+            for (int n = 0; n < 2; ++n) { gv[bj][n] = *(const f32x4*)(gp + bj * HALF + n * 4);
+                an[bj][n] = Hn ? *(const f32x4*)(gn + col0 + bj * HALF + n * 4) * (1.0f + *(const f32x4*)(scn + (size_t)(u.pm >> 3) * 12288 + col0 + bj * HALF + n * 4)) : (f32x4){0.f, 0.f, 0.f, 0.f}; }
 #pragma unroll
         for (int ai = 0; ai < 2; ++ai)
 #pragma unroll
-            for (int m = 0; m < 4; ++m) { const size_t off = (size_t)(row0 + ai * HALF + m * 16) * 2048 + col0;
-#pragma unroll
-                for (int bj = 0; bj < 2; ++bj)
-#pragma unroll
-                    for (int n = 0; n < 2; ++n) { const f32x4 bs = *(const f32x4*)(base + off + bj * HALF + n * 16); *(f32x4*)(out + off + bj * HALF + n * 16) = bs + gv[bj][n] * acc[ai][bj][m][n]; } }
+            for (int m = 0; m < 4; ++m) { const int row = row0 + ai * HALF + m * 16; const size_t off = (size_t)row * 2048 + col0; float s2 = 0.f;
+#pragma unroll
+                for (int bj = 0; bj < 2; ++bj) { const f32x4 b0 = *(const f32x4*)(base + off + bj * HALF), b1 = *(const f32x4*)(base + off + bj * HALF + 4);
+                    const f32x4 o0 = b0 + gv[bj][0] * acc[ai][bj][m][0], o1 = b1 + gv[bj][1] * acc[ai][bj][m][1];
+                    *(f32x4*)(out + off + bj * HALF) = o0; *(f32x4*)(out + off + bj * HALF + 4) = o1;
+                    if (Hn) { s2 += ((o0[0] * o0[0] + o0[1] * o0[1]) + (o0[2] * o0[2] + o0[3] * o0[3])) + ((o1[0] * o1[0] + o1[1] * o1[1]) + (o1[2] * o1[2] + o1[3] * o1[3]));
+                        *(u32x4*)(Hn + off + bj * HALF) = pack8(o0 * an[bj][0], o1 * an[bj][1]); } }
+                if (Hn) { s2 += __shfl_xor(s2, 16); s2 += __shfl_xor(s2, 32); if (fq == 0) ssn[(size_t)row * 32 + u.pn * 4 + wc] = s2; }
+            }
     }
 };
 
@@ -176,9 +202,26 @@
 __device__ __forceinline__ float dpp_shr2(float old, float v) { return __builtin_bit_cast(float, __builtin_amdgcn_update_dpp(__builtin_bit_cast(int, old), __builtin_bit_cast(int, v), 0x112, 0xf, 0xf, false)); }
 struct EpiFfnIn {
     static constexpr bool PERM = true, AFTER_DRAIN = false;
-    bf16_t* ACT; float* halo_first; float* halo_last; const float* cw; const float* cb; PG8_LAS float* exch;
-    __device__ __forceinline__ void operator()(const f32x4 (&acc)[2][2][4][2], const Unit& u, int wr, int wc, int fr, int fq) const {
+    bf16_t* ACT; float* halo_first; float* halo_last; const float* cw; const float* cb; PG8_LAS float* exch; const float *ss, *cv;
+    __device__ __forceinline__ void operator()(f32x4 (&acc)[2][2][4][2], const Unit& u, int wr, int wc, int fr, int fq) const {
+        asm volatile("" : "+v"(fr), "+v"(fq));
         const int jj0 = wc * 32 + 8 * fq, jcol = u.pn * 128 + jj0;
+        build_rtab(ss, u.pm * BM, exch + 1536, wr, wc, fr, fq);
+        {
+            f32x4 cv4[2][2];
+#pragma unroll
+            for (int bj = 0; bj < 2; ++bj)
+#pragma unroll
+                for (int n = 0; n < 2; ++n) cv4[bj][n] = *(const f32x4*)(cv + (size_t)(u.pm >> 3) * 11008 + u.pn * BM + bj * HALF + jj0 + 4 * n);
+#pragma unroll
+            for (int ai = 0; ai < 2; ++ai)
+#pragma unroll
+                for (int m = 0; m < 4; ++m) { const float r = exch[1536 + ai * HALF + wr * 64 + m * 16 + fr];
+#pragma unroll
+                    for (int bj = 0; bj < 2; ++bj)
+#pragma unroll
+                        for (int n = 0; n < 2; ++n) acc[ai][bj][m][n] = acc[ai][bj][m][n] * r + cv4[bj][n]; }
+        }
         if (fr >= 14) { const int r2 = fr - 14;
 #pragma unroll
             for (int bj = 0; bj < 2; ++bj)
@@ -225,8 +268,8 @@
     }
 };
 template <class Epi, class Sched, bool ALIGN_EPI = false, bool SP2 = false>
-__device__ __forceinline__ void gemm_phase(PG8_LAS unsigned char* lds, const Gemm g, const Sched& S, const Epi& E) {
-    int tid = threadIdx.x; asm volatile("" : "+v"(tid));
+__device__ __forceinline__ void gemm_phase(PG8_LAS unsigned char* lds, const Gemm g, const Sched& S, const Epi& E, int tid_in) {
+    int tid = tid_in; asm volatile("" : "+v"(tid));
     const int wid = __builtin_amdgcn_readfirstlane(tid >> 6), lane = tid & 63, wr = wid >> 2, wc = wid & 3, fr = lane & 15, fq = lane >> 4;
     const int K = g.K, nt = K / BK;
     unsigned voffA[2], voffB[2];
@@ -355,8 +398,13 @@
        I_OD_W_IN, I_OD_SINKS, I_OD_A_RE, I_OD_A_IM, I_OD_B_RE, I_OD_B_IM, I_OD_C_RE, I_OD_C_IM, I_OD_D, I_OD_LOG_DT, I_OD_GLU_W, I_OD_GLU_B, I_OD_W_OUT,
        I_FFN_W_IN, I_FFN_CONV_W, I_FFN_CONV_B, I_FFN_W_OUT, N_INPUTS };
 constexpr size_t MiB = 1u << 20;
-constexpr size_t WS_CTL = 0, CTL_ZERO_BYTES = MiB;
-constexpr size_t WS_MOD = 1 * MiB;
+constexpr size_t WS_CTL = 0, CTL_ZERO_BYTES = 2 * MiB;
+constexpr size_t WS_SS = 516 * MiB;
+constexpr size_t WS_CVEC = 524288;
+constexpr int CV_EVIN = 0, CV_ODIN = 2 * 4 * 5120, CV_FFIN = CV_ODIN + 2 * 4 * 2304;
+constexpr int CV_TOTAL = CV_FFIN + 4 * 4 * 11008;
+constexpr size_t WS_CVPART = 526 * MiB;
+constexpr size_t WS_MOD = 11 * MiB;
 constexpr size_t WS_COSA = 2 * MiB, WS_SINA = 4 * MiB, WS_COSC = 6 * MiB, WS_SINC = 7 * MiB;
 constexpr size_t WS_S5T = 8 * MiB;
 constexpr size_t WS_WGATE = 10 * MiB;
@@ -387,7 +435,7 @@
 struct Params { const float* in[N_INPUTS]; float* out; unsigned char* ws; int lo, hi, li, pad; };
 typedef const __attribute__((address_space(4))) Params* KP;
 #define KPREF(P, kp0) KP kp_ = (kp0); asm volatile("" : "+s"(kp_)); const __attribute__((address_space(4))) Params& P = *kp_
-#define PHASE_IDS() int tid = threadIdx.x; asm volatile("" : "+v"(tid)); const int lane = tid & 63, wave = __builtin_amdgcn_readfirstlane(tid >> 6); int bx = blockIdx.x; asm volatile("" : "+s"(bx)); const int G = gridDim.x; (void)lane; (void)wave; (void)G
+#define PHASE_IDS() int tid = kwave_ * 64 + (int)__builtin_amdgcn_mbcnt_hi(~0u, __builtin_amdgcn_mbcnt_lo(~0u, 0u)); asm volatile("" : "+v"(tid)); const int lane = tid & 63, wave = __builtin_amdgcn_readfirstlane(tid >> 6); int bx = blockIdx.x; asm volatile("" : "+s"(bx)); const int G = gridDim.x; (void)lane; (void)wave; (void)G
 #define XB_TMO      128
 #define XB_XCNT(j)  (256  + 64 * (j))
 #define XB_XSUB(j)  (1280 + 64 * (j))
@@ -405,13 +453,14 @@
     if ((++_sp & 255u) == 0u) { if (xb_ld(&(bar)[XB_TMO])) break; if (_sp > XB_SPIN_CAP) { atomicAdd(&(bar)[XB_TMO], 1u); break; } } } } while (0)
 
 struct XcdBarrier {
-    unsigned* bar; unsigned x;
+    unsigned* bar; unsigned x; unsigned w0;
     volatile LAS unsigned* st;
 };
 
 __device__ __forceinline__ XcdBarrier xcd_barrier_post(unsigned* bar, volatile LAS unsigned* st) {
     XcdBarrier b; b.bar = bar; b.x = xb_xcc_id(); b.st = st;
     if (threadIdx.x == 0) (void)xb_add(&bar[XB_XCNT(b.x)], 1u);
+    b.w0 = 0u;
     return b;
 }
 __device__ __forceinline__ void xcd_barrier_complete(unsigned* bar, unsigned x, unsigned& nloc, unsigned& nx) {
@@ -431,7 +480,7 @@
 __device__ __forceinline__ void xcd_barrier(const XcdBarrier& b) {
     asm volatile("s_waitcnt vmcnt(0)" ::: "memory");
     __syncthreads();
-    if (threadIdx.x == 0) {
+    if (b.w0 != 0u && __builtin_amdgcn_mbcnt_hi(~0u, __builtin_amdgcn_mbcnt_lo(~0u, 0u)) == 0u) {
         unsigned* bar = b.bar;
         __builtin_amdgcn_s_waitcnt(0);
         unsigned nloc = b.st[0], nx = b.st[1];
@@ -457,7 +506,7 @@
     __syncthreads();
 }
 
-__device__ __forceinline__ void phase_ada(KP kp0, LAS unsigned char* lds) { KPREF(P, kp0); PHASE_IDS();
+__device__ __forceinline__ void phase_ada(KP kp0, int kwave_, LAS unsigned char* lds) { KPREF(P, kp0); PHASE_IDS();
     LAS float* cond = (LAS float*)lds;
     LAS float* part = (LAS float*)(lds + 32768);
     const float* c = P.in[I_C];
@@ -487,9 +536,9 @@
     }
 }
 
-__constant__ int TRJOBS[7][6] = {
-    {I_EV_W_IN, 2048, 5120, 2, 1, 12}, {I_EV_W_OUT, 2048, 2048, 2, 0, 52}, {I_OD_W_IN, 2048, 2304, 2, 2, 68}, {I_OD_W_OUT, 2048, 2048, 2, 0, 86},
-    {I_OD_GLU_W, 1024, 1024, 2, 0, 102}, {I_FFN_W_IN, 2048, 11008, 4, 3, 106}, {I_FFN_W_OUT, 5504, 2048, 4, 0, 278} };
+__constant__ int TRJOBS[7][8] = {
+    {I_EV_W_IN, 2048, 5120, 2, 1, 12, CV_EVIN, 0}, {I_EV_W_OUT, 2048, 2048, 2, 0, 52, -1, 0}, {I_OD_W_IN, 2048, 2304, 2, 2, 68, CV_ODIN, 1}, {I_OD_W_OUT, 2048, 2048, 2, 0, 86, -1, 0},
+    {I_OD_GLU_W, 1024, 1024, 2, 0, 102, -1, 0}, {I_FFN_W_IN, 2048, 11008, 4, 3, 106, CV_FFIN, 2}, {I_FFN_W_OUT, 5504, 2048, 4, 0, 278, -1, 0} };
 __device__ __forceinline__ int cmap(int type, int n) {
     if (type == 1) { if (n >= 2048) return n; const int tile = n >> 8, j = n & 255, bj = j >> 7, jj = j & 127; return tile * 256 + (jj >> 6) * 128 + bj * 64 + (jj & 63); }
     if (type == 2) {
@@ -500,38 +549,49 @@
     if (type == 3) { const int tile = n >> 8, j = n & 255; return (j >> 7) * 5504 + tile * 128 + (j & 127); }
     return n;
 }
-__device__ __forceinline__ void tr_item(const float* W, int K, int N, bf16* WT, int k0, int srcc0, int dstr0, LAS float* scr, int lane) {
-#pragma unroll 8
-    for (int i = 0; i < 32; ++i) { const int kk = 2 * i + (lane >> 5); scr[kk * 33 + (lane & 31)] = W[(size_t)(k0 + kk) * N + srcc0 + (lane & 31)]; }
+__device__ __forceinline__ void tr_item(const float* W, int K, int N, bf16* WT, int k0, int c0a, int c0b, int dstr0, LAS float* scr, int lane, float* cv, const float* sh) {
+    const int csrc = ((lane & 8) ? c0b : c0a) + (lane & 7) * 4, cl = (lane & 15) * 4;
+#pragma unroll
+    for (int i = 0; i < 16; ++i) { const int kk = 4 * i + (lane >> 4); const f32x4 v = *(const f32x4*)(W + (size_t)(k0 + kk) * N + csrc);
+        LAS float* d = scr + kk * 65 + cl; d[0] = v[0]; d[1] = v[1]; d[2] = v[2]; d[3] = v[3]; }
     LDS_WAIT(); asm volatile("" ::: "memory");
     const int c = lane & 7;
 #pragma unroll
-    for (int j = 0; j < 4; ++j) { const int n = (lane >> 3) + 8 * j; const LAS float* s = scr + (8 * c) * 33 + n;
-        u32x4 o; o.x = cvt_pk_bf16(s[0 * 33], s[1 * 33]); o.y = cvt_pk_bf16(s[2 * 33], s[3 * 33]); o.z = cvt_pk_bf16(s[4 * 33], s[5 * 33]); o.w = cvt_pk_bf16(s[6 * 33], s[7 * 33]);
+    for (int j = 0; j < 8; ++j) { const int n = (lane >> 3) + 8 * j; const LAS float* s = scr + (8 * c) * 65 + n;
+        u32x4 o; o.x = cvt_pk_bf16(s[0 * 65], s[1 * 65]); o.y = cvt_pk_bf16(s[2 * 65], s[3 * 65]); o.z = cvt_pk_bf16(s[4 * 65], s[5 * 65]); o.w = cvt_pk_bf16(s[6 * 65], s[7 * 65]);
         *(u32x4*)(WT + (size_t)(dstr0 + n) * K + k0 + 8 * c) = o; }
+    if (cv) { float a0 = 0.f, a1 = 0.f, a2 = 0.f, a3 = 0.f;
+#pragma unroll 16
+        for (int k = 0; k < 64; ++k) { const float w = scr[k * 65 + lane]; a0 += sh[k0 + k] * w; a1 += sh[12288 + k0 + k] * w; a2 += sh[2 * 12288 + k0 + k] * w; a3 += sh[3 * 12288 + k0 + k] * w; }
+        cv[dstr0 + lane] = a0; cv[N + dstr0 + lane] = a1; cv[2 * N + dstr0 + lane] = a2; cv[3 * N + dstr0 + lane] = a3; }
     LDS_WAIT(); asm volatile("" ::: "memory");
 }
 __device__ __forceinline__ void sincos_rev(double ang, float& s, float& c) {
     double rev = ang * 0.15915494309189535; rev -= floor(rev); const float fr = (float)rev;
     s = __builtin_amdgcn_sinf(fr); c = __builtin_amdgcn_cosf(fr);
 }
-__device__ __forceinline__ void phase_prep(KP kp0, LAS unsigned char* lds) { KPREF(P, kp0); PHASE_IDS();
-    LAS float* scr = (LAS float*)(lds + wave * 16384);
+__device__ __forceinline__ void phase_prep(KP kp0, int kwave_, LAS unsigned char* lds) { KPREF(P, kp0); PHASE_IDS();
+    LAS float* scr = (LAS float*)(lds + wave * 16640);
     const int gw = bx * 8 + wave, NGW = G * 8;
+    const float* mod = (const float*)(P.ws + WS_MOD); float* cvpart = (float*)(P.ws + WS_CVPART);
     int total = 0;
 #pragma unroll
-    for (int q = 0; q < 7; ++q) total += TRJOBS[q][3] * (TRJOBS[q][1] / 64) * (TRJOBS[q][2] / 32);
+    for (int q = 0; q < 7; ++q) total += TRJOBS[q][3] * (TRJOBS[q][1] / 64) * (TRJOBS[q][2] / 64);
     for (int it = gw; it < total; it += NGW) {
         int r = it, j = 0;
 #pragma unroll
-        for (int q = 0; q < 6; ++q) { const int cnt = TRJOBS[q][3] * (TRJOBS[q][1] / 64) * (TRJOBS[q][2] / 32); if (j == q && r >= cnt) { r -= cnt; j = q + 1; } }
-        const int K = TRJOBS[j][1], N = TRJOBS[j][2], per = (K / 64) * (N / 32), li = r / per, rr = r % per, nblk = N / 32, kb = rr / nblk, nb = rr % nblk;
+        for (int q = 0; q < 6; ++q) { const int cnt = TRJOBS[q][3] * (TRJOBS[q][1] / 64) * (TRJOBS[q][2] / 64); if (j == q && r >= cnt) { r -= cnt; j = q + 1; } }
+        const int K = TRJOBS[j][1], N = TRJOBS[j][2], per = (K / 64) * (N / 64), li = r / per, rr = r % per, nblk = N / 64, kb = rr / nblk, nb = rr % nblk, cvo = TRJOBS[j][6], sel = TRJOBS[j][7];
         const float* src = P.in[TRJOBS[j][0]] + (size_t)li * K * N;
         bf16* dst = (bf16*)(P.ws + (size_t)TRJOBS[j][5] * MiB) + (size_t)li * K * N;
-        tr_item(src, K, N, dst, 64 * kb, cmap(TRJOBS[j][4], 32 * nb), 32 * nb, scr, lane);
-    }
-    for (int it = gw; it < 256; it += NGW) { const int mat = it >> 3, rr = it & 7, kb = rr >> 2, nb = rr & 3, gate = mat & 1, eb = mat >> 1;
-        tr_item(P.in[gate ? I_EV_GX_W : I_EV_GA_W] + (size_t)eb * 16384, 128, 128, (bf16*)(P.ws + WS_WGATE) + ((size_t)eb * 256 + gate * 128) * 128, 64 * kb, 32 * nb, 32 * nb, scr, lane); }
+        const int layer = sel == 0 ? 2 * li : (sel == 1 ? 2 * li + 1 : li);
+        tr_item(src, K, N, dst, 64 * kb, cmap(TRJOBS[j][4], 64 * nb), cmap(TRJOBS[j][4], 64 * nb + 32), 64 * nb, scr, lane,
+                cvo >= 0 ? cvpart + ((size_t)kb * CV_TOTAL + cvo + (size_t)li * 4 * N) : nullptr, mod + (size_t)layer * 4 * 12288 + (sel == 2 ? 3 * DM : 0));
+    }
+    for (int it = gw; it < 64; it += NGW) { const int mat = it >> 1, kb = it & 1, gate = mat & 1, eb = mat >> 1;
+#pragma unroll
+        for (int nb = 0; nb < 2; ++nb)
+            tr_item(P.in[gate ? I_EV_GX_W : I_EV_GA_W] + (size_t)eb * 16384, 128, 128, (bf16*)(P.ws + WS_WGATE) + ((size_t)eb * 256 + gate * 128) * 128, 64 * kb, 64 * nb, 64 * nb + 32, 64 * nb, scr, lane, nullptr, nullptr); }
     const int gt = bx * 512 + tid, NT = G * 512;
     const int* pos = (const int*)P.in[I_POS];
     float* cosA = (float*)(P.ws + WS_COSA); float* sinA = (float*)(P.ws + WS_SINA); float* cosC = (float*)(P.ws + WS_COSC); float* sinC = (float*)(P.ws + WS_SINC);
@@ -552,28 +612,31 @@
     }
 }
 
-__device__ __forceinline__ void phase_norm(KP kp0, int l, int which) { KPREF(P, kp0); PHASE_IDS();
-    const float* x = (l == 0 && which == 0) ? P.in[I_X] : P.out;
-    const float* gwt = P.in[which ? I_NORM_FFN : I_NORM_MIX] + l * DM;
-    const float* modl = (const float*)(P.ws + WS_MOD) + (size_t)l * 4 * 12288 + (which ? 3 * DM : 0);
-    bf16* H = (bf16*)(P.ws + WS_H);
+__device__ __forceinline__ void phase_norm0(KP kp0, int kwave_) { KPREF(P, kp0); PHASE_IDS();
+    const float* x = P.in[I_X]; const float* gwt = P.in[I_NORM_MIX];
+    const float* modl = (const float*)(P.ws + WS_MOD);
+    bf16* H = (bf16*)(P.ws + WS_H); float* ss = (float*)(P.ws + WS_SS);
     const int gw = bx * 8 + wave, NGW = G * 8;
     for (int row = gw; row < MT; row += NGW) {
         const f32x4* xr = (const f32x4*)(x + (size_t)row * DM) + lane;
-        f32x4 v[8]; float ss = 0.f;
-#pragma unroll
-        for (int j = 0; j < 8; ++j) { v[j] = xr[64 * j]; ss += (v[j][0] * v[j][0] + v[j][1] * v[j][1]) + (v[j][2] * v[j][2] + v[j][3] * v[j][3]); }
-        const float rstd = rsqrtf(wave_sum(ss) * (1.0f / DM) + 1e-6f);
-        const float* sh = modl + (size_t)(row >> 11) * 12288; const float* sc = sh + DM;
+        f32x4 v[8]; float s2 = 0.f;
+#pragma unroll
+        for (int j = 0; j < 8; ++j) { v[j] = xr[64 * j]; s2 += (v[j][0] * v[j][0] + v[j][1] * v[j][1]) + (v[j][2] * v[j][2] + v[j][3] * v[j][3]); }
+        s2 = wave_sum(s2); if (lane < 32) ss[(size_t)row * 32 + lane] = lane == 0 ? s2 : 0.f;
+        const float* sc = modl + (size_t)(row >> 11) * 12288 + DM;
         u32x2* o8 = (u32x2*)(H + (size_t)row * DM) + lane;
 #pragma unroll
         for (int j = 0; j < 8; ++j) { const int col = (lane + 64 * j) * 4;
-            const f32x4 g4 = *(const f32x4*)(gwt + col), s4 = *(const f32x4*)(sc + col), h4 = *(const f32x4*)(sh + col);
-            const f32x4 y = v[j] * rstd * g4 * (1.0f + s4) + h4;
+            const f32x4 y = v[j] * *(const f32x4*)(gwt + col) * (1.0f + *(const f32x4*)(sc + col));
             u32x2 w; w.x = cvt_pk_bf16(y[0], y[1]); w.y = cvt_pk_bf16(y[2], y[3]); o8[64 * j] = w; }
     }
-}
-__device__ __forceinline__ void phase_final(KP kp0) { KPREF(P, kp0); PHASE_IDS();
+    { const float* cvpart = (const float*)(P.ws + WS_CVPART); float* cvec = (float*)(P.ws + WS_CVEC);
+      for (int i = bx * 512 + tid; i < CV_TOTAL; i += G * 512) { float s = 0.f;
+#pragma unroll 8
+          for (int kb = 0; kb < 32; ++kb) s += cvpart[(size_t)kb * CV_TOTAL + i];
+          cvec[i] = s; } }
+}
+__device__ __forceinline__ void phase_final(KP kp0, int kwave_) { KPREF(P, kp0); PHASE_IDS();
     const float* gwt = P.in[I_NORM_FINAL];
     const int gw = bx * 8 + wave, NGW = G * 8;
     for (int row = gw; row < MT; row += NGW) {
@@ -587,7 +650,7 @@
     }
 }
 
-__device__ __forceinline__ void phase_attn_a_naive(KP kp0) { KPREF(P, kp0); PHASE_IDS();
+__device__ __forceinline__ void phase_attn_a_naive(KP kp0, int kwave_) { KPREF(P, kp0); PHASE_IDS();
     const bf16* Q = (const bf16*)(P.ws + WS_Q); const bf16* K = (const bf16*)(P.ws + WS_K); const bf16* V = (const bf16*)(P.ws + WS_V); bf16* MIX = (bf16*)(P.ws + WS_MIX);
     const int gw = bx * 8 + wave, NGW = G * 8;
     for (int task = gw; task < MT * 8; task += NGW) {
@@ -605,7 +668,7 @@
         *(unsigned*)(MIX + (size_t)row * 2048 + h * 128 + 2 * lane) = cvt_pk_bf16(o0 * inv, o1 * inv);
     }
 }
-__device__ __forceinline__ void phase_attn_c_naive(KP kp0, int o_idx) { KPREF(P, kp0); PHASE_IDS();
+__device__ __forceinline__ void phase_attn_c_naive(KP kp0, int kwave_, int o_idx) { KPREF(P, kp0); PHASE_IDS();
     const bf16* Q = (const bf16*)(P.ws + WS_Q); const bf16* K = (const bf16*)(P.ws + WS_K); const bf16* V = (const bf16*)(P.ws + WS_V); bf16* MIX = (bf16*)(P.ws + WS_MIX);
     const int gw = bx * 8 + wave, NGW = G * 8;
     for (int task = gw; task < MT * 16; task += NGW) {
@@ -621,7 +684,7 @@
         MIX[(size_t)row * 2048 + h * 64 + lane] = f2bf(o / (l + exp2f(sk - m)));
     }
 }
-__device__ __forceinline__ void phase_lru1_naive(KP kp0, int e) { KPREF(P, kp0); PHASE_IDS();
+__device__ __forceinline__ void phase_lru1_naive(KP kp0, int kwave_, int e) { KPREF(P, kp0); PHASE_IDS();
     const bf16* XB = (const bf16*)(P.ws + WS_XB); float* XC = (float*)(P.ws + WS_XC);
     const float* cw = P.in[I_EV_CONV_W] + (size_t)e * 4 * 1024; const float* cb = P.in[I_EV_CONV_B] + e * 1024;
     const int gt = bx * 512 + tid, NT = G * 512;
@@ -631,7 +694,7 @@
         for (int i = 0; i < 4; ++i) { const int tt = t - 3 + i; if (tt >= 0) acc += cw[i * 1024 + c] * bf2f(XB[(size_t)(row - 3 + i) * 1024 + c]); }
         XC[idx] = acc; }
 }
-__device__ __forceinline__ void phase_lru2_naive(KP kp0, int e) { KPREF(P, kp0); PHASE_IDS();
+__device__ __forceinline__ void phase_lru2_naive(KP kp0, int kwave_, int e) { KPREF(P, kp0); PHASE_IDS();
     const float* XC = (const float*)(P.ws + WS_XC); float* LA = (float*)(P.ws + WS_LA); float* LB = (float*)(P.ws + WS_LB);
     const int gt = bx * 512 + tid, NT = G * 512;
     for (int idx = gt; idx < MT * 1024; idx += NT) { const int row = idx >> 10, c = idx & 1023, blk = c >> 7, j = c & 127;
@@ -645,7 +708,7 @@
         const float log_a = -8.0f * r * sp, a = expf(log_a), mult = sqrtf(-expm1f(2.0f * log_a));
         LA[idx] = a; LB[idx] = mult * ig * xr[j]; }
 }
-__device__ __forceinline__ void phase_lru3_naive(KP kp0) { KPREF(P, kp0); PHASE_IDS();
+__device__ __forceinline__ void phase_lru3_naive(KP kp0, int kwave_) { KPREF(P, kp0); PHASE_IDS();
     const float* LA = (const float*)(P.ws + WS_LA); const float* LB = (const float*)(P.ws + WS_LB); const bf16* YB = (const bf16*)(P.ws + WS_YB); bf16* MIX = (bf16*)(P.ws + WS_MIX);
     if (wave != 0) return;
     for (int task = bx; task < 64; task += G) { const int b = task >> 4, c = (task & 15) * 64 + lane;
@@ -655,7 +718,7 @@
             h = LA[idx] * h + LB[idx];
             MIX[(size_t)(b * SEQ + t) * 2048 + 1024 + c] = f2bf(h * bf2f(YB[idx])); } }
 }
-__device__ __forceinline__ void phase_s5_naive(KP kp0, int o_idx) { KPREF(P, kp0); PHASE_IDS();
+__device__ __forceinline__ void phase_s5_naive(KP kp0, int kwave_, int o_idx) { KPREF(P, kp0); PHASE_IDS();
     const bf16* U = (const bf16*)(P.ws + WS_XB); bf16* Z = (bf16*)(P.ws + WS_YB);
     if (wave != 0) return;
     for (int bg = bx; bg < 256; bg += G) { const int b = bg >> 6, g = bg & 63;
@@ -681,12 +744,9 @@
             if (lane < 16) Z[row * 1024 + g * 16 + lane] = f2bf(zo); }
     }
 }
-__device__ __forceinline__ void phase_ffn_fix(KP kp0, int l) { KPREF(P, kp0); PHASE_IDS();
-    const float* hf = (const float*)(P.ws + WS_HALO_F); const float* hl = (const float*)(P.ws + WS_HALO_L); bf16* ACT = (bf16*)(P.ws + WS_ACT);
-    const float* cw = P.in[I_FFN_CONV_W] + (size_t)l * 3 * DFF2; const float* cb = P.in[I_FFN_CONV_B] + (size_t)l * DFF2;
-    const int gt = bx * 512 + tid, NT = G * 512;
-    for (int idx = gt; idx < 32 * 2 * DFF; idx += NT) { const int j = idx % DFF, rr = (idx / DFF) & 1, pm = idx / (2 * DFF);
-        if ((pm & 7) == 0) continue;
+__device__ __forceinline__ void ffn_fix_panel(const float* hf, const float* hl, bf16* ACT, const float* cw, const float* cb, int pm, int tid) {
+    if ((pm & 7) == 0) return;
+    for (int idx = tid; idx < 2 * DFF; idx += 512) { const int j = idx % DFF, rr = idx / DFF;
         float o[2];
 #pragma unroll
         for (int bj = 0; bj < 2; ++bj) { const int col = bj * DFF + j;
@@ -705,7 +765,7 @@
 __device__ __forceinline__ bf16x8v cat8(const s16x4 a, const s16x4 b) { return (bf16x8v){a[0], a[1], a[2], a[3], b[0], b[1], b[2], b[3]}; }
 
 template <int MODE>
-__device__ __forceinline__ void phase_attn(KP kp0, LAS unsigned char* lds, int o_idx) { KPREF(P, kp0); PHASE_IDS();
+__device__ __forceinline__ void phase_attn(KP kp0, int kwave_, LAS unsigned char* lds, int o_idx) { KPREF(P, kp0); PHASE_IDS();
     constexpr int NKS = MODE == 0 ? 8 : 4;
     constexpr int NDT = MODE == 0 ? 4 : 2;
     constexpr int NH = 1;
@@ -821,7 +881,7 @@
     }
 }
 
-__device__ __forceinline__ void phase_s5(KP kp0, LAS unsigned char* lds, int o_idx) { KPREF(P, kp0); PHASE_IDS();
+__device__ __forceinline__ void phase_s5(KP kp0, int kwave_, LAS unsigned char* lds, int o_idx) { KPREF(P, kp0); PHASE_IDS();
     const bf16* U = (const bf16*)(P.ws + WS_XB); bf16* Z = (bf16*)(P.ws + WS_YB);
     LAS unsigned char* uL = lds;
     LAS unsigned char* hL = lds + 65536 + wave * 8704;
@@ -879,7 +939,7 @@
     }
 }
 
-__device__ __forceinline__ void phase_lru(KP kp0, LAS unsigned char* lds, int e) { KPREF(P, kp0); PHASE_IDS();
+__device__ __forceinline__ void phase_lru(KP kp0, int kwave_, LAS unsigned char* lds, int e) { KPREF(P, kp0); PHASE_IDS();
     const bf16* XB = (const bf16*)(P.ws + WS_XB); const bf16* YB = (const bf16*)(P.ws + WS_YB); bf16* MIX = (bf16*)(P.ws + WS_MIX);
     LAS unsigned char* xcL = lds;
     LAS float* aL = (LAS float*)(lds + 69632); LAS float* bL = (LAS float*)(lds + 86016);
@@ -954,6 +1014,9 @@
 #endif
 #ifndef NREP_M
 #define NREP_M 1
+#endif
+#ifndef NREP_MB
+#define NREP_MB 1
 #endif
 #ifndef NREP_E
 #define NREP_E 1
@@ -967,67 +1030,68 @@
 __global__ void __launch_bounds__(512, 2) fwd(Params P) {
     extern __shared__ __attribute__((aligned(16))) unsigned char lds_raw[];
     LAS unsigned char* lds = (LAS unsigned char*)lds_raw;
+    const int kwave = __builtin_amdgcn_readfirstlane((int)threadIdx.x >> 6);
     for (int u = threadIdx.x; u < (LDS_BYTES - LDSCTL_OFF) / 4; u += 512) ((LAS unsigned*)(lds + LDSCTL_OFF))[u] = 0u;
     __syncthreads();
     const KP kp = (KP)__builtin_amdgcn_kernarg_segment_ptr();
     const int ph_lo = kp->lo, ph_hi = kp->hi;
     unsigned* barw = (unsigned*)(kp->ws + WS_CTL) + CW_BAR + kp->li * XCD_BAR_WORDS;
-    XcdBarrier bar; bar.bar = barw; bar.x = 0; bar.st = nullptr;
+    XcdBarrier bar; bar.bar = barw; bar.x = 0; bar.w0 = 0u; bar.st = nullptr;
     if (ph_hi - ph_lo > 1) bar = xcd_barrier_post(barw, (volatile LAS unsigned*)(lds + LDSCTL_OFF + 64));
+    bar.w0 = (kwave == 0) ? 1u : 0u;
 #define RUN(p) (ph_lo <= (p) && (p) < ph_hi)
 #define SEAM(p) do { if (RUN(p) && RUN((p) + 1)) xcd_barrier(bar); } while (0)
 
-    if (RUN(0)) for (int rep = 0; rep < NREP_P; ++rep) phase_ada(kp, lds);
+    if (RUN(0)) for (int rep = 0; rep < NREP_P; ++rep) phase_ada(kp, kwave, lds);
     SEAM(0);
-    if (RUN(1)) for (int rep = 0; rep < NREP_P; ++rep) phase_prep(kp, lds);
+    if (RUN(1)) for (int rep = 0; rep < NREP_P; ++rep) phase_prep(kp, kwave, lds);
     SEAM(1);
     for (int l = 0; l < NLAYER; ++l) {
         const int pb = 2 + 11 * l, e = l >> 1; const bool odd = (l & 1) != 0;
-        if (RUN(pb + 0)) for (int rep = 0; rep < NREP_E; ++rep) phase_norm(kp, l, 0);
-        SEAM(pb + 0);
-        if (RUN(pb + 1)) for (int rep = 0; rep < NREP_G; ++rep) { KPREF(P, kp); int bx = blockIdx.x; asm volatile("" : "+s"(bx)); const int G = gridDim.x; const bf16* H = (const bf16*)(P.ws + WS_H); bf16* Qb = (bf16*)(P.ws + WS_Q);
+        if (RUN(pb + 0) && l == 0) for (int rep = 0; rep < NREP_E; ++rep) phase_norm0(kp, kwave);
+        if (l == 0) SEAM(pb + 0);
+        if (RUN(pb + 1)) for (int rep = 0; rep < NREP_G; ++rep) { KPREF(P, kp); const int kwave_ = kwave; PHASE_IDS(); const bf16* H = (const bf16*)(P.ws + WS_H); bf16* Qb = (bf16*)(P.ws + WS_Q);
             if (!odd) { pg8::Gemm g{H, (const bf16*)(P.ws + WS_W_EVIN) + (size_t)e * EVEN_IN * DM, MT, EVEN_IN, DM}; pg8::StaticOrder S; S.init(MT, EVEN_IN, G, bx);
-                pg8::EpiEvenIn E{Qb, (const float*)(P.ws + WS_COSA), (const float*)(P.ws + WS_SINA), QSCALE_A};
-                pg8::gemm_phase<pg8::EpiEvenIn, pg8::StaticOrder, true, true>(lds, g, S, E); }
+                pg8::EpiEvenIn E{Qb, (const float*)(P.ws + WS_COSA), (const float*)(P.ws + WS_SINA), QSCALE_A, (const float*)(P.ws + WS_SS) + (size_t)(2 * l) * MT * 32, (const float*)(P.ws + WS_CVEC) + CV_EVIN + (size_t)e * 4 * EVEN_IN, (LAS float*)(lds + RING_BYTES + 6144)};
+                pg8::gemm_phase<pg8::EpiEvenIn, pg8::StaticOrder, true, true>(lds, g, S, E, tid); }
             else { pg8::Gemm g{H, (const bf16*)(P.ws + WS_W_ODIN) + (size_t)e * ODD_IN * DM, MT, ODD_IN, DM}; pg8::StaticOrder S; S.init(MT, ODD_IN, G, bx);
-                pg8::EpiOddIn E{Qb, (bf16*)(P.ws + WS_K), (bf16*)(P.ws + WS_V), (bf16*)(P.ws + WS_XB), (const float*)(P.ws + WS_COSC), (const float*)(P.ws + WS_SINC), QSCALE_C};
-                pg8::gemm_phase<pg8::EpiOddIn, pg8::StaticOrder, true, true>(lds, g, S, E); }
+                pg8::EpiOddIn E{Qb, (bf16*)(P.ws + WS_K), (bf16*)(P.ws + WS_V), (bf16*)(P.ws + WS_XB), (const float*)(P.ws + WS_COSC), (const float*)(P.ws + WS_SINC), QSCALE_C, (const float*)(P.ws + WS_SS) + (size_t)(2 * l) * MT * 32, (const float*)(P.ws + WS_CVEC) + CV_ODIN + (size_t)e * 4 * ODD_IN, (LAS float*)(lds + RING_BYTES + 6144)};
+                pg8::gemm_phase<pg8::EpiOddIn, pg8::StaticOrder, true, true>(lds, g, S, E, tid); }
         }
         SEAM(pb + 1);
-        if (RUN(pb + 2)) for (int rep = 0; rep < NREP_M; ++rep) { if (!odd) phase_attn<0>(kp, lds, 0); else phase_attn<1>(kp, lds, e); }
-        if (RUN(pb + 3)) for (int rep = 0; rep < NREP_M; ++rep) { if (!odd) phase_lru(kp, lds, e); else phase_s5(kp, lds, e); }
+        if (RUN(pb + 2)) for (int rep = 0; rep < NREP_M; ++rep) { if (!odd) phase_attn<0>(kp, kwave, lds, 0); else phase_attn<1>(kp, kwave, lds, e); }
+        if (RUN(pb + 3)) for (int rep = 0; rep < NREP_MB; ++rep) { if (!odd) phase_lru(kp, kwave, lds, e); else phase_s5(kp, kwave, lds, e); }
         SEAM(pb + 3);
         if (RUN(pb + 4)) {
-            if (odd) for (int rep = 0; rep < NREP_G; ++rep) { KPREF(P, kp); int bx = blockIdx.x; asm volatile("" : "+s"(bx)); const int G = gridDim.x; const bf16* YBb = (const bf16*)(P.ws + WS_YB); bf16* MIX = (bf16*)(P.ws + WS_MIX); pg8::Gemm g{YBb, (const bf16*)(P.ws + WS_W_GLU) + (size_t)e * 1024 * 1024, MT, 1024, 1024}; pg8::StaticOrder S; S.init(MT, 1024, G, bx);
+            if (odd) for (int rep = 0; rep < NREP_G; ++rep) { KPREF(P, kp); const int kwave_ = kwave; PHASE_IDS(); const bf16* YBb = (const bf16*)(P.ws + WS_YB); bf16* MIX = (bf16*)(P.ws + WS_MIX); pg8::Gemm g{YBb, (const bf16*)(P.ws + WS_W_GLU) + (size_t)e * 1024 * 1024, MT, 1024, 1024}; pg8::StaticOrder S; S.init(MT, 1024, G, bx);
                 pg8::EpiGlu E{YBb, MIX, P.in[I_OD_GLU_B] + e * 1024};
-                pg8::gemm_phase<pg8::EpiGlu, pg8::StaticOrder, true, true>(lds, g, S, E); }
+                pg8::gemm_phase<pg8::EpiGlu, pg8::StaticOrder, true, true>(lds, g, S, E, tid); }
         }
         if (odd) SEAM(pb + 4);
-        if (RUN(pb + 6)) for (int rep = 0; rep < NREP_G; ++rep) { KPREF(P, kp); int bx = blockIdx.x; asm volatile("" : "+s"(bx)); const int G = gridDim.x; const bf16* MIX = (const bf16*)(P.ws + WS_MIX); const float* mod = (const float*)(P.ws + WS_MOD);
+        if (RUN(pb + 6)) for (int rep = 0; rep < NREP_G; ++rep) { KPREF(P, kp); const int kwave_ = kwave; PHASE_IDS(); const bf16* MIX = (const bf16*)(P.ws + WS_MIX); const float* mod = (const float*)(P.ws + WS_MOD);
             const bf16* W = odd ? (const bf16*)(P.ws + WS_W_ODOUT) + (size_t)e * DM * DM : (const bf16*)(P.ws + WS_W_EVOUT) + (size_t)e * DM * DM;
             pg8::Gemm g{MIX, W, MT, DM, DM}; pg8::StaticOrder S; S.init(MT, DM, G, bx);
-            pg8::EpiResid E{l == 0 ? P.in[I_X] : P.out, rep + 1 < NREP_G ? (float*)(P.ws + WS_XC) : P.out, mod + (size_t)l * 4 * 12288 + 2 * DM};
-            pg8::gemm_phase<pg8::EpiResid, pg8::StaticOrder, true, true>(lds, g, S, E);
+            pg8::EpiResid E{l == 0 ? P.in[I_X] : P.out, rep + 1 < NREP_G ? (float*)(P.ws + WS_LB) : P.out, mod + (size_t)l * 4 * 12288 + 2 * DM, rep + 1 < NREP_G ? nullptr : (bf16*)(P.ws + WS_H), P.in[I_NORM_FFN] + l * DM, mod + (size_t)l * 4 * 12288 + 4 * DM, (float*)(P.ws + WS_SS) + (size_t)(2 * l + 1) * MT * 32};
+            pg8::gemm_phase<pg8::EpiResid, pg8::StaticOrder, true, true>(lds, g, S, E, tid);
         }
         SEAM(pb + 6);
-        if (RUN(pb + 7)) for (int rep = 0; rep < NREP_E; ++rep) phase_norm(kp, l, 1);
-        SEAM(pb + 7);
-        if (RUN(pb + 8)) for (int rep = 0; rep < NREP_G; ++rep) { KPREF(P, kp); int bx = blockIdx.x; asm volatile("" : "+s"(bx)); const int G = gridDim.x; const bf16* H = (const bf16*)(P.ws + WS_H);
+        if (RUN(pb + 8)) for (int rep = 0; rep < NREP_G; ++rep) { KPREF(P, kp); const int kwave_ = kwave; PHASE_IDS(); const bf16* H = (const bf16*)(P.ws + WS_H);
             pg8::Gemm g{H, (const bf16*)(P.ws + WS_W_FFIN) + (size_t)l * DFF2 * DM, MT, DFF2, DM}; pg8::StaticOrder S; S.init(MT, DFF2, G, bx);
-            pg8::EpiFfnIn E{(bf16*)(P.ws + WS_ACT), (float*)(P.ws + WS_HALO_F), (float*)(P.ws + WS_HALO_L), P.in[I_FFN_CONV_W] + (size_t)l * 3 * DFF2, P.in[I_FFN_CONV_B] + (size_t)l * DFF2, (LAS float*)(lds + RING_BYTES)};
-            pg8::gemm_phase<pg8::EpiFfnIn, pg8::StaticOrder, true, true>(lds, g, S, E);
+            pg8::EpiFfnIn E{(bf16*)(P.ws + WS_ACT), (float*)(P.ws + WS_HALO_F), (float*)(P.ws + WS_HALO_L), P.in[I_FFN_CONV_W] + (size_t)l * 3 * DFF2, P.in[I_FFN_CONV_B] + (size_t)l * DFF2, (LAS float*)(lds + RING_BYTES), (const float*)(P.ws + WS_SS) + (size_t)(2 * l + 1) * MT * 32, (const float*)(P.ws + WS_CVEC) + CV_FFIN + (size_t)l * 4 * DFF2};
+            pg8::gemm_phase<pg8::EpiFfnIn, pg8::StaticOrder, true, true>(lds, g, S, E, tid);
         }
         SEAM(pb + 8);
-        if (RUN(pb + 9)) for (int rep = 0; rep < NREP_E; ++rep) phase_ffn_fix(kp, l);
-        SEAM(pb + 9);
-        if (RUN(pb + 10)) for (int rep = 0; rep < NREP_G; ++rep) { KPREF(P, kp); int bx = blockIdx.x; asm volatile("" : "+s"(bx)); const int G = gridDim.x; const bf16* ACT = (const bf16*)(P.ws + WS_ACT); const float* mod = (const float*)(P.ws + WS_MOD);
+        if (RUN(pb + 10)) for (int rep = 0; rep < NREP_G; ++rep) { KPREF(P, kp); const int kwave_ = kwave; PHASE_IDS(); const bf16* ACT = (const bf16*)(P.ws + WS_ACT); const float* mod = (const float*)(P.ws + WS_MOD);
             pg8::Gemm g{ACT, (const bf16*)(P.ws + WS_W_FFOUT) + (size_t)l * DM * DFF, MT, DM, DFF}; pg8::StaticOrder S; S.init(MT, DM, G, bx);
-            pg8::EpiResid E{P.out, rep + 1 < NREP_G ? (float*)(P.ws + WS_XC) : P.out, mod + (size_t)l * 4 * 12288 + 5 * DM};
-            pg8::gemm_phase<pg8::EpiResid, pg8::StaticOrder, true, true>(lds, g, S, E);
+            { pg8::Unit fu; int lastpm = -1; for (int i = 0; S.next(i, fu); ++i) if (fu.pm != lastpm) { lastpm = fu.pm;
+                ffn_fix_panel((const float*)(P.ws + WS_HALO_F), (const float*)(P.ws + WS_HALO_L), (bf16*)(P.ws + WS_ACT), P.in[I_FFN_CONV_W] + (size_t)l * 3 * DFF2, P.in[I_FFN_CONV_B] + (size_t)l * DFF2, fu.pm, tid); }
+              asm volatile("s_waitcnt vmcnt(0)" ::: "memory"); __syncthreads(); }
+            pg8::EpiResid E{P.out, rep + 1 < NREP_G ? (float*)(P.ws + WS_LB) : P.out, mod + (size_t)l * 4 * 12288 + 5 * DM, (rep + 1 < NREP_G || l == NLAYER - 1) ? nullptr : (bf16*)(P.ws + WS_H), P.in[I_NORM_MIX] + (l + 1 < NLAYER ? l + 1 : l) * DM, mod + (size_t)(l + 1 < NLAYER ? l + 1 : l) * 4 * 12288 + DM, (float*)(P.ws + WS_SS) + (size_t)(2 * l + 2) * MT * 32};
+            pg8::gemm_phase<pg8::EpiResid, pg8::StaticOrder, true, true>(lds, g, S, E, tid);
         }
         SEAM(pb + 10);
     }
-    if (RUN(N_PHASES - 1)) phase_final(kp);
+    if (RUN(N_PHASES - 1)) phase_final(kp, kwave);
 #undef RUN
 #undef SEAM
 }
```

After: 4.268 ms. No clear change (-1.4%).
